# Optimization experiments

Measured on AMD Instinct MI355X. Metric: run time of the kernel, lower is better.

The kernel has to match this reference:

```python
"""Hybrid YOCO-style decoder trunk.

Layers 0..N_A_LAYERS-1 (self-decoder): pre-RMSNorm -> S5 complex-diagonal state-space mixer
(64 channel groups of 16, each driving one 64-dim complex state, associative scan over
positions, Re(C x) + D u, GELU, GLU) -> residual; pre-RMSNorm -> SwiGLU FFN -> residual.
After the last S5 layer (including its FFN) one shared K/V for multi-head latent attention
is computed (low-rank compressed latent + decoupled rotary key, key QK-norm). Layers
N_A_LAYERS..DEPTH-1 (cross-decoder): pre-RMSNorm -> MLA queries (own low-rank q path,
query QK-norm, rotary) attending causally to the shared K/V -> output projection ->
residual; pre-RMSNorm -> SwiGLU FFN -> residual.

Inputs: x (BATCH, SEQ, D_MODEL) float32, positions (BATCH, SEQ) int32, weights.
Output: (BATCH, SEQ, D_MODEL).
"""
import math
import jax
import jax.numpy as jnp
from jax import lax

D_MODEL = 1024
BATCH = 32
SEQ = 2048
DEPTH = 4

N_A_LAYERS = max(1, DEPTH // 2)
N_B_LAYERS = DEPTH - N_A_LAYERS

SSM_GROUP = 16
SSM_GROUPS = D_MODEL // SSM_GROUP
SSM_STATE = 64
STEP_MIN = 1e-3
STEP_MAX = 1e-1

N_HEADS = 16
QK_NOPE_DIM = 64
QK_ROPE_DIM = 32
QK_DIM = QK_NOPE_DIM + QK_ROPE_DIM
V_DIM = 64
Q_LORA_RANK = 384
KV_LORA_RANK = 256
ROPE_THETA = 10000.0
Q_BLOCK = 128

D_FF = -(-8 * D_MODEL // (3 * 256)) * 256

EPS = 1e-6
NEG_INF = -1e30


def rms_norm(x, gain):
    xf = x.astype(jnp.float32)
    y = xf * lax.rsqrt(jnp.mean(xf * xf, axis=-1, keepdims=True) + EPS)
    return (y * gain.astype(jnp.float32)).astype(x.dtype)


def swiglu_ffn(h, w_gate_up, w_down):
    gate, up = jnp.split(h @ w_gate_up, 2, axis=-1)
    return (jax.nn.silu(gate) * up) @ w_down


def cmul(ar, ai, br, bi):
    return ar * br - ai * bi, ar * bi + ai * br


def s5_mixer(h, w_in, lam_re, lam_im, log_step, b_re, b_im, c_re, c_im, d_skip, w_glu):
    bsz, seq, _ = h.shape
    f32 = jnp.float32
    u = (h @ w_in).reshape(bsz, seq, SSM_GROUPS, SSM_GROUP).astype(f32)
    step = jnp.exp(log_step.astype(f32))[:, None]
    lr, li = lam_re.astype(f32), lam_im.astype(f32)
    decay = jnp.exp(lr * step)
    a_re, a_im = decay * jnp.cos(li * step), decay * jnp.sin(li * step)
    den = lr * lr + li * li
    f_re = ((a_re - 1.0) * lr + a_im * li) / den
    f_im = (a_im * lr - (a_re - 1.0) * li) / den
    br, bi = cmul(f_re[..., None], f_im[..., None], b_re.astype(f32), b_im.astype(f32))
    cr, ci = c_re.astype(f32), c_im.astype(f32)

    def combine(e_i, e_j):
        ar_i, ai_i, xr_i, xi_i = e_i
        ar_j, ai_j, xr_j, xi_j = e_j
        ar, ai = cmul(ar_j, ai_j, ar_i, ai_i)
        xr, xi = cmul(ar_j, ai_j, xr_i, xi_i)
        return ar, ai, xr + xr_j, xi + xi_j

    def scan_sequence(u_seq):
        bu_re = jnp.einsum('gnk,lgk->lgn', br, u_seq)
        bu_im = jnp.einsum('gnk,lgk->lgn', bi, u_seq)
        ar_seq = jnp.broadcast_to(a_re, bu_re.shape)
        ai_seq = jnp.broadcast_to(a_im, bu_im.shape)
        _, _, xr, xi = lax.associative_scan(combine, (ar_seq, ai_seq, bu_re, bu_im), axis=0)
        return jnp.einsum('gkn,lgn->lgk', cr, xr) - jnp.einsum('gkn,lgn->lgk', ci, xi)

    y = lax.map(scan_sequence, u)
    y = y + d_skip.astype(f32).reshape(SSM_GROUPS, SSM_GROUP) * u
    z = jax.nn.gelu(y.reshape(bsz, seq, D_MODEL)).astype(h.dtype)
    val, gate = jnp.split(z @ w_glu, 2, axis=-1)
    return val * jax.nn.sigmoid(gate)


def rope_tables(positions):
    inv_freq = ROPE_THETA ** (-jnp.arange(0, QK_ROPE_DIM, 2, dtype=jnp.float32) / QK_ROPE_DIM)
    ang = positions.astype(jnp.float32)[..., None] * inv_freq
    return jnp.cos(ang), jnp.sin(ang)


def apply_rope(x, cos, sin):
    x1, x2 = jnp.split(x.astype(jnp.float32), 2, axis=-1)
    return jnp.concatenate([x1 * cos - x2 * sin, x1 * sin + x2 * cos], axis=-1).astype(x.dtype)


def mla_shared_kv(h, w_kv_a, kv_a_norm, w_kv_b, k_nope_norm, k_rope_norm, cos, sin):
    bsz, seq, _ = h.shape
    ckv = h @ w_kv_a
    c_kv = rms_norm(ckv[..., :KV_LORA_RANK], kv_a_norm)
    k_rope = apply_rope(rms_norm(ckv[..., KV_LORA_RANK:], k_rope_norm), cos, sin)
    kv = (c_kv @ w_kv_b).reshape(bsz, seq, N_HEADS, QK_NOPE_DIM + V_DIM)
    k_nope = rms_norm(kv[..., :QK_NOPE_DIM], k_nope_norm)
    v = kv[..., QK_NOPE_DIM:]
    k_rope = jnp.broadcast_to(k_rope[:, :, None, :], (bsz, seq, N_HEADS, QK_ROPE_DIM))
    k = jnp.concatenate([k_nope, k_rope], axis=-1)
    return k.transpose(0, 2, 1, 3), v.transpose(0, 2, 1, 3)


def mla_queries(h, w_q_a, q_a_norm, w_q_b, q_nope_norm, q_rope_norm, cos, sin):
    bsz, seq, _ = h.shape
    c_q = rms_norm(h @ w_q_a, q_a_norm)
    q = (c_q @ w_q_b).reshape(bsz, seq, N_HEADS, QK_DIM)
    q_nope = rms_norm(q[..., :QK_NOPE_DIM], q_nope_norm)
    q_rope = apply_rope(rms_norm(q[..., QK_NOPE_DIM:], q_rope_norm),
                        cos[:, :, None, :], sin[:, :, None, :])
    return jnp.concatenate([q_nope, q_rope], axis=-1).transpose(0, 2, 1, 3)


def causal_block_attention(q, k, v):
    bsz, n_heads, seq, dk = q.shape
    dv = v.shape[-1]
    n_blocks = seq // Q_BLOCK
    q_blocks = q.reshape(bsz, n_heads, n_blocks, Q_BLOCK, dk).transpose(2, 0, 1, 3, 4)
    scale = 1.0 / math.sqrt(dk)
    key_pos = jnp.arange(seq)

    def one_block(args):
        q_blk, blk_idx = args
        s = jnp.einsum('bhqd,bhkd->bhqk', q_blk, k).astype(jnp.float32) * scale
        query_pos = blk_idx * Q_BLOCK + jnp.arange(Q_BLOCK)
        s = jnp.where(key_pos[None, :] <= query_pos[:, None], s, NEG_INF)
        p = jax.nn.softmax(s, axis=-1).astype(v.dtype)
        return jnp.einsum('bhqk,bhkd->bhqd', p, v)

    o = lax.map(one_block, (q_blocks, jnp.arange(n_blocks)))
    return o.transpose(1, 2, 0, 3, 4).reshape(bsz, n_heads, seq, dv)


def setup_inputs(seed: int = 0) -> dict:
    key = jax.random.key(seed)
    ks = jax.random.split(key, 32)
    f32 = jnp.float32

    def dense(k, shape, fan_in):
        return jax.random.normal(k, shape, f32) * fan_in ** -0.5

    def gain(k, shape):
        return 1.0 + 0.02 * jax.random.normal(k, shape, f32)

    na, nb = N_A_LAYERS, N_B_LAYERS
    g, n, kk = SSM_GROUPS, SSM_STATE, SSM_GROUP
    x = jax.random.normal(ks[0], (BATCH, SEQ, D_MODEL), f32)
    positions = (jnp.arange(SEQ, dtype=jnp.int32)[None, :]
                 + jax.random.randint(ks[1], (BATCH, 1), 0, SEQ, dtype=jnp.int32))
    mix_norm = gain(ks[2], (DEPTH, D_MODEL))
    ffn_norm = gain(ks[3], (DEPTH, D_MODEL))
    ffn_w_gate_up = dense(ks[4], (DEPTH, D_MODEL, 2 * D_FF), D_MODEL)
    ffn_w_down = dense(ks[5], (DEPTH, D_FF, D_MODEL), D_FF)
    ssm_w_in = dense(ks[6], (na, D_MODEL, D_MODEL), D_MODEL)
    ssm_lambda_re = -0.5 + 0.01 * jax.random.normal(ks[7], (na, g, n), f32)
    ssm_lambda_im = (jnp.pi * jnp.arange(n, dtype=f32)
                     + 0.01 * jax.random.normal(ks[8], (na, g, n), f32))
    ssm_log_step = jax.random.uniform(ks[9], (na, g), f32,
                                      minval=math.log(STEP_MIN), maxval=math.log(STEP_MAX))
    ssm_b_re = dense(ks[10], (na, g, n, kk), 2 * kk)
    ssm_b_im = dense(ks[11], (na, g, n, kk), 2 * kk)
    ssm_c_re = dense(ks[12], (na, g, kk, n), 2 * n)
    ssm_c_im = dense(ks[13], (na, g, kk, n), 2 * n)
    ssm_d = jax.random.normal(ks[14], (na, D_MODEL), f32)
    ssm_w_glu = dense(ks[15], (na, D_MODEL, 2 * D_MODEL), D_MODEL)
    kv_in_norm = gain(ks[16], (D_MODEL,))
    mla_w_kv_a = dense(ks[17], (D_MODEL, KV_LORA_RANK + QK_ROPE_DIM), D_MODEL)
    mla_kv_a_norm = gain(ks[18], (KV_LORA_RANK,))
    mla_w_kv_b = dense(ks[19], (KV_LORA_RANK, N_HEADS * (QK_NOPE_DIM + V_DIM)), KV_LORA_RANK)
    mla_k_nope_norm = gain(ks[20], (QK_NOPE_DIM,))
    mla_k_rope_norm = gain(ks[21], (QK_ROPE_DIM,))
    mla_w_q_a = dense(ks[22], (nb, D_MODEL, Q_LORA_RANK), D_MODEL)
    mla_q_a_norm = gain(ks[23], (nb, Q_LORA_RANK))
    mla_w_q_b = dense(ks[24], (nb, Q_LORA_RANK, N_HEADS * QK_DIM), Q_LORA_RANK)
    mla_q_nope_norm = gain(ks[25], (nb, QK_NOPE_DIM))
    mla_q_rope_norm = gain(ks[26], (nb, QK_ROPE_DIM))
    mla_w_o = dense(ks[27], (nb, N_HEADS * V_DIM, D_MODEL), N_HEADS * V_DIM)
    return {
        'x': x, 'positions': positions,
        'mix_norm': mix_norm, 'ffn_norm': ffn_norm,
        'ffn_w_gate_up': ffn_w_gate_up, 'ffn_w_down': ffn_w_down,
        'ssm_w_in': ssm_w_in, 'ssm_lambda_re': ssm_lambda_re, 'ssm_lambda_im': ssm_lambda_im,
        'ssm_log_step': ssm_log_step, 'ssm_b_re': ssm_b_re, 'ssm_b_im': ssm_b_im,
        'ssm_c_re': ssm_c_re, 'ssm_c_im': ssm_c_im, 'ssm_d': ssm_d, 'ssm_w_glu': ssm_w_glu,
        'kv_in_norm': kv_in_norm, 'mla_w_kv_a': mla_w_kv_a, 'mla_kv_a_norm': mla_kv_a_norm,
        'mla_w_kv_b': mla_w_kv_b, 'mla_k_nope_norm': mla_k_nope_norm,
        'mla_k_rope_norm': mla_k_rope_norm,
        'mla_w_q_a': mla_w_q_a, 'mla_q_a_norm': mla_q_a_norm, 'mla_w_q_b': mla_w_q_b,
        'mla_q_nope_norm': mla_q_nope_norm, 'mla_q_rope_norm': mla_q_rope_norm,
        'mla_w_o': mla_w_o,
    }


def reference(x, positions, mix_norm, ffn_norm, ffn_w_gate_up, ffn_w_down,
              ssm_w_in, ssm_lambda_re, ssm_lambda_im, ssm_log_step, ssm_b_re, ssm_b_im,
              ssm_c_re, ssm_c_im, ssm_d, ssm_w_glu,
              kv_in_norm, mla_w_kv_a, mla_kv_a_norm, mla_w_kv_b, mla_k_nope_norm,
              mla_k_rope_norm, mla_w_q_a, mla_q_a_norm, mla_w_q_b, mla_q_nope_norm,
              mla_q_rope_norm, mla_w_o):
    bsz, seq, _ = x.shape
    cos, sin = rope_tables(positions)
    k_shared, v_shared = None, None
    for layer in range(DEPTH):
        h = rms_norm(x, mix_norm[layer])
        if layer < N_A_LAYERS:
            i = layer
            x = x + s5_mixer(h, ssm_w_in[i], ssm_lambda_re[i], ssm_lambda_im[i], ssm_log_step[i],
                             ssm_b_re[i], ssm_b_im[i], ssm_c_re[i], ssm_c_im[i], ssm_d[i],
                             ssm_w_glu[i])
        else:
            j = layer - N_A_LAYERS
            if j == 0:
                k_shared, v_shared = mla_shared_kv(rms_norm(x, kv_in_norm), mla_w_kv_a,
                                                   mla_kv_a_norm, mla_w_kv_b, mla_k_nope_norm,
                                                   mla_k_rope_norm, cos, sin)
            q = mla_queries(h, mla_w_q_a[j], mla_q_a_norm[j], mla_w_q_b[j],
                            mla_q_nope_norm[j], mla_q_rope_norm[j], cos, sin)
            o = causal_block_attention(q, k_shared, v_shared)
            o = o.transpose(0, 2, 1, 3).reshape(bsz, seq, N_HEADS * V_DIM)
            x = x + o @ mla_w_o[j]
        x = x + swiglu_ffn(rms_norm(x, ffn_norm[layer]), ffn_w_gate_up[layer], ffn_w_down[layer])
    return x
```

## Files before the change

kernel.hip:

```cpp
#include <hip/hip_runtime.h>
#include <hip/hip_cooperative_groups.h>
#include <cstdio>
#include <cstdint>
namespace cg = cooperative_groups;

#define LAS __attribute__((address_space(3)))
typedef unsigned short bf16_t;
typedef short bf16x8 __attribute__((ext_vector_type(8)));
typedef float f32x4 __attribute__((ext_vector_type(4)));
typedef float f32x16 __attribute__((ext_vector_type(16)));
typedef unsigned u32x4 __attribute__((ext_vector_type(4)));
typedef unsigned u32x2 __attribute__((ext_vector_type(2)));
typedef float f32x2_t __attribute__((ext_vector_type(2)));
typedef __bf16 bf16x2_t __attribute__((ext_vector_type(2)));

constexpr int T = 65536, DM = 1024, SEQ = 2048, NB = 32, FF = 2816, NH = 16;
constexpr float EPS = 1e-6f;
constexpr float QSCALE = 0.14724444f;

constexpr size_t MiB = 1u << 20;
constexpr size_t WS_WIN = 0, WS_WGLU = 4 * MiB, WS_WGU = 12 * MiB, WS_WDN = 56 * MiB, WS_WQKVA = 78 * MiB, WS_WQA3 = 80 * MiB,
                 WS_WQB = 81 * MiB, WS_WKVB = 84 * MiB, WS_WO = 85 * MiB, WS_BTY = 90 * MiB, WS_BTP = 114 * MiB, WS_AC = 130 * MiB,
                 WS_ROPE = 131 * MiB, WS_SLOT = 139 * MiB, WS_SLOT2 = 147 * MiB, WS_XB = 155 * MiB,
                 WS_KF = 283 * MiB, WS_VT = 475 * MiB, WS_R = 603 * MiB, WS_END = 1024 * MiB;
constexpr size_t WS_BAR = 130 * MiB + 512 * 1024, WS_BAR_BYTES = 16384;
constexpr size_t WS_AG = 283 * MiB, WS_WST = 475 * MiB, WS_Z = 603 * MiB;
constexpr size_t WS_FFA = WS_R, WS_KVRAW = WS_R, WS_QRAW = WS_R, WS_O = WS_R + 196 * MiB, WS_QKVA = WS_R + 300 * MiB;

enum { I_X = 0, I_POS, I_MIXN, I_FFNN, I_WGU, I_WDN, I_SWIN, I_LRE, I_LIM, I_LSTEP, I_BRE, I_BIM, I_CRE, I_CIM, I_SD, I_SGLU,
       I_KVINN, I_WKVA, I_KVAN, I_WKVB, I_KNOPEN, I_KROPEN, I_WQA, I_QAN, I_WQB, I_QNOPEN, I_QROPEN, I_WO, N_IN };

__device__ __forceinline__ int opq_v(int v) { asm volatile("" : "+v"(v)); return v; }
__device__ __forceinline__ int opq_s(int v) { asm volatile("" : "+s"(v)); return v; }
__device__ __forceinline__ int lane_id_opq() { unsigned z = 0u; asm volatile("" : "+v"(z)); return (int)__builtin_amdgcn_mbcnt_hi(~0u, __builtin_amdgcn_mbcnt_lo(~0u, z)); }
__device__ __forceinline__ unsigned cvtpk(float lo, float hi) { f32x2_t v = {lo, hi}; bf16x2_t b = __builtin_convertvector(v, bf16x2_t); return __builtin_bit_cast(unsigned, b); }
__device__ __forceinline__ float bflo(unsigned w) { return __uint_as_float(w << 16); }
__device__ __forceinline__ float bfhi(unsigned w) { return __uint_as_float(w & 0xffff0000u); }
__device__ __forceinline__ float sigmoidf_(float x) { return __builtin_amdgcn_rcpf(1.0f + __builtin_amdgcn_exp2f(-1.4426950408889634f * x)); }
__device__ __forceinline__ float gelu_tanh(float x) { const float u = 1.5957691216057308f * (x + 0.044715f * x * x * x); return x * sigmoidf_(u); }

namespace pg8 {
constexpr int BM = 256, BK = 64, HALF = 128, HTB = HALF * BK * 2, STAGE_BYTES = 8 * HTB, NXCD = 8, WGM = 8;
__host__ __device__ __forceinline__ int lds_byte(int r, int c) { const int st = (r >> 4) * 2 + (c >> 5), rr = r & 15, cc = c & 31, ob = rr * 64 + cc * 2; return st * 1024 + (ob ^ (((ob >> 9) & 1) << 5)); }
__host__ __device__ __forceinline__ void stage_rc(int b, int& R, int& C) { const int st = b / 1024, sb = b % 1024, swz = sb ^ (((sb >> 9) & 1) << 5); R = (st >> 1) * 16 + swz / 64; C = (st & 1) * 32 + (swz % 64) / 2; }
__host__ __device__ __forceinline__ int perm32(int rho) { const int n = rho >> 4, i = rho & 15; return 8 * (i >> 2) + 4 * n + (i & 3); }

struct Unit { int pm, pn, pg; };
struct Gemm { const bf16_t* A; const bf16_t* Bt; int K, lda, ldb; long gsA, gsB; };

struct Sched {
    int nM, nN, nwg, nG, G, c;
    __device__ void init(int M, int N, int nG_, int G_, int c_) { nM = M / BM; nN = N / BM; nwg = nM * nN; nG = nG_; G = G_; c = c_; }
    __device__ bool next(int i, Unit& u) const {
        const long L = (long)i * G + c; if (L >= (long)nwg * nG) return false;
        u.pg = (int)(L / nwg); int wgid = (int)(L % nwg);
        { const int q = nwg / NXCD, r = nwg % NXCD, xcd = wgid % NXCD, off = wgid / NXCD; wgid = (xcd < r ? xcd * (q + 1) : r * (q + 1) + (xcd - r) * q) + off; }
        const int nig = WGM * nN, gid = wgid / nig, fm = gid * WGM, gsz = (nM - fm) < WGM ? (nM - fm) : WGM;
        u.pm = fm + ((wgid % nig) % gsz); u.pn = (wgid % nig) / gsz; return true;
    }
};

template <class Epi, bool ALIGN_EPI>
__device__ __forceinline__ void gemm_phase(LAS unsigned char* lds, const Gemm g, const Sched& S, const Epi& E, int tid_in) {
    int tid_ = tid_in; asm volatile("" : "+v"(tid_));
    const int tid = tid_, wid = __builtin_amdgcn_readfirstlane(tid >> 6), lane = tid & 63, wr = wid >> 2, wc = wid & 3, fr = lane & 15, fq = lane >> 4;
    const int K = g.K, nt = K / BK;
    unsigned voffA[2], voffB[2];
#pragma unroll
    for (int i = 0; i < 2; ++i) { int R, C; stage_rc(tid * 16 + i * 8192, R, C); const int Rb = (R & ~31) + perm32(R & 31);
        voffA[i] = (unsigned)(R * g.lda + C) * 2u; voffB[i] = (unsigned)(Rb * g.ldb + C) * 2u; }
    const size_t kstep = (size_t)(BK * 2);
    const size_t hsA = (size_t)HALF * g.lda * 2, hsB = (size_t)HALF * g.ldb * 2;
    const size_t tsA = 2 * hsA, tsB = 2 * hsB;
    const unsigned ldsw = (unsigned)wid * 1024u;
    const int aoff = lds_byte(wr * 64 + fr, fq * 8), boff = lds_byte(wc * 32 + fr, fq * 8);
#define PG8_SA(b, h) (((b) * 2 + (h)) * HTB)
#define PG8_SB(b, h) ((4 + (b) * 2 + (h)) * HTB)
#define PG8_STAGE(bufoff, gbase, voff) do { _Pragma("unroll") for (int _i = 0; _i < 2; ++_i) \
        __builtin_amdgcn_global_load_lds((const unsigned*)((const char*)(gbase) + (voff)[_i]), (LAS unsigned*)(lds + (bufoff) + ldsw + _i * 8192), 16, 0, 0); } while (0)
#define PG8_LDA(dst, b, h) do { _Pragma("unroll") for (int m = 0; m < 4; ++m) _Pragma("unroll") for (int k = 0; k < 2; ++k) dst[m][k] = *(const LAS bf16x8*)(lds + PG8_SA(b, h) + aoff + m * 2048 + k * 1024); } while (0)
#define PG8_LDB(dst, b, h) do { _Pragma("unroll") for (int n = 0; n < 2; ++n) _Pragma("unroll") for (int k = 0; k < 2; ++k) dst[n][k] = *(const LAS bf16x8*)(lds + PG8_SB(b, h) + boff + n * 2048 + k * 1024); } while (0)
#define PG8_MMA(ai, bj, At, Bt) do { __builtin_amdgcn_s_setprio(1); _Pragma("unroll") for (int m = 0; m < 4; ++m) _Pragma("unroll") for (int n = 0; n < 2; ++n) _Pragma("unroll") for (int k = 0; k < 2; ++k) \
        acc[ai][bj][m][n] = __builtin_amdgcn_mfma_f32_16x16x32_bf16(Bt[n][k], At[m][k], acc[ai][bj][m][n], 0, 0, 0); __builtin_amdgcn_s_setprio(0); } while (0)
#define PG8_WAIT_V(n) asm volatile("s_waitcnt vmcnt(" #n ")" ::: "memory")
#define PG8_WAIT_L(n) asm volatile("s_waitcnt lgkmcnt(" #n ")" ::: "memory")
#define PG8_BAR __builtin_amdgcn_s_barrier()
#define PG8_SCHED __builtin_amdgcn_sched_barrier(0)
    Unit cur, nxt; int ui = 0;
    if (!S.next(0, cur)) return;
    f32x4 acc[2][2][4][2];
#pragma unroll
    for (int a = 0; a < 2; ++a)
#pragma unroll
        for (int b = 0; b < 2; ++b)
#pragma unroll
            for (int m = 0; m < 4; ++m)
#pragma unroll
                for (int n = 0; n < 2; ++n) acc[a][b][m][n] = (f32x4){0.f, 0.f, 0.f, 0.f};
    bf16x8 At[4][2], B0[2][2], B1[2][2];
    const char* cA = (const char*)(g.A + (size_t)cur.pg * g.gsA) + (size_t)cur.pm * tsA;
    const char* cB = (const char*)(g.Bt + (size_t)cur.pg * g.gsB) + (size_t)cur.pn * tsB;
    PG8_STAGE(PG8_SB(0, 0), cB, voffB); PG8_STAGE(PG8_SB(0, 1), cB + hsB, voffB); PG8_STAGE(PG8_SA(0, 0), cA, voffA); PG8_STAGE(PG8_SA(0, 1), cA + hsA, voffA);
    if (wr == 1) PG8_BAR;
    PG8_WAIT_V(2); PG8_BAR;
    PG8_STAGE(PG8_SB(1, 0), cB + kstep, voffB); PG8_STAGE(PG8_SA(1, 0), cA + kstep, voffA); PG8_STAGE(PG8_SB(1, 1), cB + hsB + kstep, voffB);
    PG8_WAIT_V(6); PG8_BAR;
    for (;;) {
        const bool has_next = S.next(ui + 1, nxt);
        const char* nA = has_next ? (const char*)(g.A + (size_t)nxt.pg * g.gsA) + (size_t)nxt.pm * tsA : cA;
        const char* nB = has_next ? (const char*)(g.Bt + (size_t)nxt.pg * g.gsB) + (size_t)nxt.pn * tsB : cB;
        for (int t = 0; t < nt; t += 2) {
            const bool last = (t == nt - 2);
            const char* a1 = cA + (size_t)(t + 1) * kstep;
            const char* a2 = last ? nA : cA + (size_t)(t + 2) * kstep; const char* b2 = last ? nB : cB + (size_t)(t + 2) * kstep;
            const char* a3 = a2 + kstep; const char* b3 = b2 + kstep;
            PG8_LDB(B0, 0, 0); PG8_LDB(B1, 0, 1); PG8_SCHED; PG8_LDA(At, 0, 0); PG8_STAGE(PG8_SA(1, 1), a1 + hsA, voffA);
            PG8_WAIT_V(8); PG8_WAIT_L(0); PG8_BAR; PG8_MMA(0, 0, At, B0); PG8_MMA(0, 1, At, B1); PG8_BAR; PG8_SCHED;
            PG8_LDA(At, 0, 1); PG8_STAGE(PG8_SB(0, 0), b2, voffB); PG8_STAGE(PG8_SB(0, 1), b2 + hsB, voffB); PG8_STAGE(PG8_SA(0, 0), a2, voffA);
            PG8_WAIT_V(8); PG8_WAIT_L(0); PG8_BAR; PG8_MMA(1, 0, At, B0); PG8_MMA(1, 1, At, B1); PG8_BAR; PG8_SCHED;
            PG8_LDB(B0, 1, 0); PG8_LDB(B1, 1, 1); PG8_SCHED; PG8_LDA(At, 1, 0); PG8_STAGE(PG8_SA(0, 1), a2 + hsA, voffA);
            PG8_WAIT_V(8); PG8_WAIT_L(0); PG8_BAR; PG8_MMA(0, 0, At, B0); PG8_MMA(0, 1, At, B1); PG8_BAR; PG8_SCHED;
            PG8_LDA(At, 1, 1); PG8_STAGE(PG8_SB(1, 0), b3, voffB); PG8_STAGE(PG8_SB(1, 1), b3 + hsB, voffB); PG8_STAGE(PG8_SA(1, 0), a3, voffA);
            PG8_WAIT_V(8); PG8_WAIT_L(0); PG8_BAR; PG8_MMA(1, 0, At, B0); PG8_MMA(1, 1, At, B1); PG8_BAR; PG8_SCHED;
        }
        if constexpr (ALIGN_EPI) { if (wr == 0) PG8_BAR; }
        E(acc, cur, wr, wc, fr, fq);
        if (!has_next) break;
#pragma unroll
        for (int a = 0; a < 2; ++a)
#pragma unroll
            for (int b = 0; b < 2; ++b)
#pragma unroll
                for (int m = 0; m < 4; ++m)
#pragma unroll
                    for (int n = 0; n < 2; ++n) acc[a][b][m][n] = (f32x4){0.f, 0.f, 0.f, 0.f};
        cur = nxt; cA = nA; cB = nB; ++ui;
        if constexpr (ALIGN_EPI) { if (wr == 1) PG8_BAR; }
    }
    PG8_WAIT_V(0);
    if constexpr (!ALIGN_EPI) { if (wr == 0) PG8_BAR; }
    PG8_BAR;
#undef PG8_SA
#undef PG8_SB
#undef PG8_STAGE
#undef PG8_LDA
#undef PG8_LDB
#undef PG8_MMA
#undef PG8_WAIT_V
#undef PG8_WAIT_L
#undef PG8_BAR
#undef PG8_SCHED
}

struct RowScale {
    const float* slots; int s0, npf; float inv_n;
    __device__ __forceinline__ float get(int row, int fq) const {
        const float* p = slots + (size_t)row * 32 + s0 + fq * npf; float s = 0.f;
        for (int i = 0; i < npf; ++i) s += p[i];
        s += __shfl_xor(s, 16); s += __shfl_xor(s, 32);
        return rsqrtf(s * inv_n + EPS);
    }
};
__device__ __forceinline__ float ssq8(const f32x4& a, const f32x4& b) { return (a[0] * a[0] + a[1] * a[1]) + (a[2] * a[2] + a[3] * a[3]) + (b[0] * b[0] + b[1] * b[1]) + (b[2] * b[2] + b[3] * b[3]); }
__device__ __forceinline__ u32x4 pack8(const f32x4& a, const f32x4& b) { u32x4 w; w.x = cvtpk(a[0], a[1]); w.y = cvtpk(a[2], a[3]); w.z = cvtpk(b[0], b[1]); w.w = cvtpk(b[2], b[3]); return w; }

template <int MODE, bool SSQ> struct EpiScaleBf16 {
    bf16_t* O; int ldc; RowScale rs; float* ssq;
    __device__ __forceinline__ void operator()(const f32x4 (&acc)[2][2][4][2], const Unit& u, int wr, int wc, int fr, int fq) const {
        { const int l_ = lane_id_opq(); fr = l_ & 15; fq = l_ >> 4; }
        const int row0 = u.pm * BM + wr * 64 + fr, colb = u.pn * BM + wc * 32 + 8 * fq;
#pragma unroll
        for (int ai = 0; ai < 2; ++ai)
#pragma unroll
            for (int m = 0; m < 4; ++m) { const int row = row0 + ai * HALF + m * 16; const float r = rs.get(row, fq);
#pragma unroll
                for (int bj = 0; bj < 2; ++bj) { const int col = colb + bj * HALF; const f32x4 v0 = acc[ai][bj][m][0] * r, v1 = acc[ai][bj][m][1] * r;
                    bf16_t* p = (MODE == 0) ? O + (size_t)row * ldc + col : O + ((size_t)(col >> 4) * 4096 + (row >> 4)) * 384 + (row & 15) * 16 + (col & 15);
                    *(u32x4*)p = pack8(v0, v1);
                    if (SSQ) { float s = ssq8(v0, v1); s += __shfl_xor(s, 16); s += __shfl_xor(s, 32); if (fq == 0) ssq[(size_t)row * 32 + (u.pn * 2 + bj) * 4 + wc] = s; } }
                asm volatile("" ::: "memory"); }
    }
};
template <bool GLU> struct EpiRes {
    float* xout; bf16_t* xb; float* ssq; bool wf32;
    __device__ __forceinline__ void operator()(const f32x4 (&acc)[2][2][4][2], const Unit& u, int wr, int wc, int fr, int fq) const {
        { const int l_ = lane_id_opq(); fr = l_ & 15; fq = l_ >> 4; }
        const int row0 = u.pm * BM + wr * 64 + fr;
#pragma unroll
        for (int ai = 0; ai < 2; ++ai)
#pragma unroll
            for (int m = 0; m < 4; ++m) { const int row = row0 + ai * HALF + m * 16;
#pragma unroll
                for (int bj = 0; bj < (GLU ? 1 : 2); ++bj) { f32x4 v0, v1; int col, slot;
                    if (GLU) { col = u.pn * HALF + wc * 32 + 8 * fq; slot = u.pn * 4 + wc;
#pragma unroll
                        for (int e = 0; e < 4; ++e) { v0[e] = acc[ai][0][m][0][e] * sigmoidf_(acc[ai][1][m][0][e]); v1[e] = acc[ai][0][m][1][e] * sigmoidf_(acc[ai][1][m][1][e]); }
                    } else { col = u.pn * BM + bj * HALF + wc * 32 + 8 * fq; slot = (u.pn * 2 + bj) * 4 + wc; v0 = acc[ai][bj][m][0]; v1 = acc[ai][bj][m][1]; }
                    const size_t p = (size_t)row * DM + col; const u32x4 xw = *(const u32x4*)(xb + p);
                    const f32x4 x0 = (f32x4){bflo(xw.x), bfhi(xw.x), bflo(xw.y), bfhi(xw.y)} + v0, x1 = (f32x4){bflo(xw.z), bfhi(xw.z), bflo(xw.w), bfhi(xw.w)} + v1;
                    if (wf32) { *(f32x4*)(xout + p) = x0; *(f32x4*)(xout + p + 4) = x1; }
                    *(u32x4*)(xb + p) = pack8(x0, x1);
                    float s = ssq8(x0, x1); s += __shfl_xor(s, 16); s += __shfl_xor(s, 32); if (fq == 0) ssq[(size_t)row * 32 + slot] = s; }
                asm volatile("" ::: "memory"); }
    }
};
struct EpiSwiGLU {
    bf16_t* O; RowScale rs;
    __device__ __forceinline__ void operator()(const f32x4 (&acc)[2][2][4][2], const Unit& u, int wr, int wc, int fr, int fq) const {
        { const int l_ = lane_id_opq(); fr = l_ & 15; fq = l_ >> 4; }
        const int row0 = u.pm * BM + wr * 64 + fr, col = u.pn * HALF + wc * 32 + 8 * fq;
#pragma unroll
        for (int ai = 0; ai < 2; ++ai)
#pragma unroll
            for (int m = 0; m < 4; ++m) { const int row = row0 + ai * HALF + m * 16; const float r = rs.get(row, fq); f32x4 v0, v1;
#pragma unroll
                for (int e = 0; e < 4; ++e) { const float g0 = acc[ai][0][m][0][e] * r, g1 = acc[ai][0][m][1][e] * r;
                    v0[e] = g0 * sigmoidf_(g0) * (acc[ai][1][m][0][e] * r); v1[e] = g1 * sigmoidf_(g1) * (acc[ai][1][m][1][e] * r); }
                *(u32x4*)(O + (size_t)row * FF + col) = pack8(v0, v1); asm volatile("" ::: "memory"); }
    }
};
struct EpiSsmP {
    float* W;
    __device__ __forceinline__ void operator()(const f32x4 (&acc)[2][2][4][2], const Unit& u, int wr, int wc, int fr, int fq) const {
        { const int l_ = lane_id_opq(); fr = l_ & 15; fq = l_ >> 4; }
        const int row0 = u.pm * BM + wr * 64 + fr;
#pragma unroll
        for (int ai = 0; ai < 2; ++ai)
#pragma unroll
            for (int m = 0; m < 4; ++m) { const int row = row0 + ai * HALF + m * 16; float* p = W + ((size_t)u.pg * 4096 + row) * 128 + wc * 32 + 8 * fq;
                *(f32x4*)p = acc[ai][0][m][0]; *(f32x4*)(p + 4) = acc[ai][0][m][1]; }
    }
};
struct EpiSsmY {
    const bf16_t* Ag; const float* dskip; bf16_t* z;
    __device__ __forceinline__ void operator()(const f32x4 (&acc)[2][2][4][2], const Unit& u, int wr, int wc, int fr, int fq) const {
        { const int l_ = lane_id_opq(); fr = l_ & 15; fq = l_ >> 4; }
        const int row0 = u.pm * BM + wr * 64 + fr, k0 = (fq & 1) * 8;
#pragma unroll
        for (int ai = 0; ai < 2; ++ai)
#pragma unroll
            for (int m = 0; m < 4; ++m) { const int row = row0 + ai * HALF + m * 16;
#pragma unroll
                for (int bj = 0; bj < 2; ++bj) { const int col = bj * HALF + wc * 32 + 8 * fq, t = col >> 4;
                    const u32x4 uw = *(const u32x4*)(Ag + ((size_t)u.pg * 4096 + row) * 384 + col);
                    const f32x4 d0 = *(const f32x4*)(dskip + u.pg * 16 + k0), d1 = *(const f32x4*)(dskip + u.pg * 16 + k0 + 4);
                    f32x4 y0 = acc[ai][bj][m][0], y1 = acc[ai][bj][m][1];
                    y0[0] += d0[0] * bflo(uw.x); y0[1] += d0[1] * bfhi(uw.x); y0[2] += d0[2] * bflo(uw.y); y0[3] += d0[3] * bfhi(uw.y);
                    y1[0] += d1[0] * bflo(uw.z); y1[1] += d1[1] * bfhi(uw.z); y1[2] += d1[2] * bflo(uw.w); y1[3] += d1[3] * bfhi(uw.w);
#pragma unroll
                    for (int e = 0; e < 4; ++e) { y0[e] = gelu_tanh(y0[e]); y1[e] = gelu_tanh(y1[e]); }
                    *(u32x4*)(z + ((size_t)row * 16 + t) * DM + u.pg * 16 + k0) = pack8(y0, y1); asm volatile("" ::: "memory"); } }
    }
};
struct EpiHead {
    bf16_t* O; RowScale rs; const float* gn; const float* gr; const float* rc; const float* rsn; float osc;
    __device__ __forceinline__ void operator()(const f32x4 (&acc)[2][2][4][2], const Unit& u, int wr, int wc, int fr, int fq) const {
        { const int l_ = lane_id_opq(); fr = l_ & 15; fq = l_ >> 4; }
        const int row0 = u.pm * BM + wr * 64 + fr;
        if (u.pn < 4) { const int h = 4 * u.pn + wc;
#pragma unroll
            for (int ai = 0; ai < 2; ++ai)
#pragma unroll
                for (int m = 0; m < 4; ++m) { const int row = row0 + ai * HALF + m * 16; const float r = rs.get(row, fq);
                    const f32x4 a0 = acc[ai][0][m][0] * r, a1 = acc[ai][0][m][1] * r, b0 = acc[ai][1][m][0] * r, b1 = acc[ai][1][m][1] * r;
                    float s = ssq8(a0, a1) + ssq8(b0, b1); s += __shfl_xor(s, 16); s += __shfl_xor(s, 32);
                    const float rh = rsqrtf(s * (1.0f / 64) + EPS) * osc;
                    bf16_t* p = O + (size_t)row * 1536 + h * 96 + 8 * fq;
                    { const f32x4 g0 = *(const f32x4*)(gn + 8 * fq), g1 = *(const f32x4*)(gn + 8 * fq + 4); *(u32x4*)p = pack8(a0 * g0 * rh, a1 * g1 * rh); }
                    { const f32x4 g0 = *(const f32x4*)(gn + 32 + 8 * fq), g1 = *(const f32x4*)(gn + 32 + 8 * fq + 4); *(u32x4*)(p + 32) = pack8(b0 * g0 * rh, b1 * g1 * rh); }
                    asm volatile("" ::: "memory"); }
        } else { const int h = 8 * (u.pn - 4) + 2 * wc + (fq >> 1), i0 = (fq & 1) * 8;
#pragma unroll
            for (int ai = 0; ai < 2; ++ai)
#pragma unroll
                for (int m = 0; m < 4; ++m) { const int row = row0 + ai * HALF + m * 16; const float r = rs.get(row, fq);
                    f32x4 x1a = acc[ai][0][m][0] * r, x1b = acc[ai][0][m][1] * r, x2a = acc[ai][1][m][0] * r, x2b = acc[ai][1][m][1] * r;
                    float s = ssq8(x1a, x1b) + ssq8(x2a, x2b); s += __shfl_xor(s, 16);
                    const float rh = rsqrtf(s * (1.0f / 32) + EPS);
                    x1a = x1a * *(const f32x4*)(gr + i0) * rh; x1b = x1b * *(const f32x4*)(gr + i0 + 4) * rh; x2a = x2a * *(const f32x4*)(gr + 16 + i0) * rh; x2b = x2b * *(const f32x4*)(gr + 16 + i0 + 4) * rh;
                    const f32x4 ca = *(const f32x4*)(rc + (size_t)row * 16 + i0) * osc, cb = *(const f32x4*)(rc + (size_t)row * 16 + i0 + 4) * osc, sa = *(const f32x4*)(rsn + (size_t)row * 16 + i0) * osc, sb = *(const f32x4*)(rsn + (size_t)row * 16 + i0 + 4) * osc;
                    bf16_t* p = O + (size_t)row * 1536 + h * 96 + 64 + i0;
                    *(u32x4*)p = pack8(x1a * ca - x2a * sa, x1b * cb - x2b * sb);
                    *(u32x4*)(p + 16) = pack8(x1a * sa + x2a * ca, x1b * sb + x2b * cb);
                    asm volatile("" ::: "memory"); }
        }
    }
};
struct EpiVt {
    bf16_t* Vt; const float* slots2;
    __device__ __forceinline__ void operator()(const f32x4 (&acc)[2][2][4][2], const Unit& u, int wr, int wc, int fr, int fq) const {
        { const int l_ = lane_id_opq(); fr = l_ & 15; fq = l_ >> 4; }
        const int row0 = u.pm * BM + wr * 64 + fr;
#pragma unroll
        for (int bj = 0; bj < 2; ++bj) { const int tok0 = u.pn * BM + bj * HALF + wc * 32 + 8 * fq, b = tok0 >> 11, l = tok0 & 2047;
            float rt[8];
#pragma unroll
            for (int e = 0; e < 8; ++e) { const float* p = slots2 + (size_t)(tok0 + e) * 32 + 12; const f32x4 a = *(const f32x4*)p, b2 = *(const f32x4*)(p + 4);
                rt[e] = rsqrtf(((a[0] + a[1]) + (a[2] + a[3]) + (b2[0] + b2[1]) + (b2[2] + b2[3])) * (1.0f / 256) + EPS);
                if ((e & 1) == 1) asm volatile("" ::: "memory"); }
#pragma unroll
            for (int ai = 0; ai < 2; ++ai)
#pragma unroll
                for (int m = 0; m < 4; ++m) { const int row = row0 + ai * HALF + m * 16;
                    f32x4 v0 = acc[ai][bj][m][0], v1 = acc[ai][bj][m][1];
#pragma unroll
                    for (int e = 0; e < 4; ++e) { v0[e] *= rt[e]; v1[e] *= rt[4 + e]; }
                    *(u32x4*)(Vt + ((size_t)(b * 1024 + row)) * SEQ + l) = pack8(v0, v1); }
            asm volatile("" ::: "memory"); }
    }
};
}

struct Args { const float* in[N_IN]; float* out; unsigned char* ws; int ph_lo, ph_hi; };

__device__ __forceinline__ void sincos_rev(double rev, float& sn, float& cs) {
    const double fr = rev - rint(rev); const double q = rint(4.0 * fr); const double y = fr - 0.25 * q; const double x = 6.283185307179586 * y, x2 = x * x;
    const double s = x * (1.0 + x2 * (-1.0 / 6 + x2 * (1.0 / 120 + x2 * (-1.0 / 5040 + x2 * (1.0 / 362880 + x2 * (-1.0 / 39916800 + x2 * (1.0 / 6227020800.0)))))));
    const double c = 1.0 + x2 * (-0.5 + x2 * (1.0 / 24 + x2 * (-1.0 / 720 + x2 * (1.0 / 40320 + x2 * (-1.0 / 3628800 + x2 * (1.0 / 479001600.0 + x2 * (-1.0 / 87178291200.0)))))));
    const int qi = ((int)q) & 3;
    const double ss = (qi == 0) ? s : (qi == 1) ? c : (qi == 2) ? -s : -c;
    const double cc = (qi == 0) ? c : (qi == 1) ? -s : (qi == 2) ? -c : s;
    sn = (float)ss; cs = (float)cc;
}

__device__ __forceinline__ void tr_item(const float* W, int K, int N, const float* gain, bf16_t* dst, int ldk, int mode, int H, int drow0, LAS float* scr, int item, int lane) {
    const int nblk = N / 32, kb = item / nblk, nb = item % nblk, k0 = 64 * kb, n0 = 32 * nb;
#pragma unroll 8
    for (int i = 0; i < 32; ++i) { const int kk = 2 * i + (lane >> 5); float v = W[(size_t)(k0 + kk) * N + n0 + (lane & 31)]; if (gain) v *= gain[k0 + kk]; scr[kk * 33 + (lane & 31)] = v; }
    asm volatile("s_waitcnt lgkmcnt(0)" ::: "memory");
    int drow, extra16 = 0;
    if (mode == 0) drow = drow0 + n0;
    else if (mode == 1) { const int half = n0 / H, j = n0 % H; drow = drow0 + (j / 128) * 256 + half * 128 + (j % 128); }
    else if (mode == 2) { const int h = n0 / 128, part = (n0 % 128) / 32;
        drow = (part < 2) ? (h / 4) * 256 + part * 128 + (h % 4) * 32 : 1024 + h * 64 + (part - 2) * 32; }
    else { const int h = n0 / 96, part = (n0 % 96) / 32;
        if (part < 2) drow = (h / 4) * 256 + part * 128 + (h % 4) * 32; else { drow = 1024 + (h / 8) * 256 + ((h % 8) / 2) * 32 + (h % 2) * 16; extra16 = 112; } }
    const int c = lane & 7;
#pragma unroll
    for (int j = 0; j < 4; ++j) { const int n = (lane >> 3) + 8 * j; const LAS float* s = scr + (8 * c) * 33 + n;
        u32x4 o; o.x = cvtpk(s[0 * 33], s[1 * 33]); o.y = cvtpk(s[2 * 33], s[3 * 33]); o.z = cvtpk(s[4 * 33], s[5 * 33]); o.w = cvtpk(s[6 * 33], s[7 * 33]);
        *(u32x4*)(dst + (size_t)(drow + n + (n >= 16 ? extra16 : 0)) * ldk + k0 + 8 * c) = o; }
    asm volatile("s_waitcnt lgkmcnt(0)" ::: "memory");
}

__device__ __forceinline__ void ssm_precompute(const Args& a, LAS unsigned char* lds, int job, int tid_in) {
    const int tid = opq_v(tid_in), i = job >> 6, g = job & 63, ig = i * 64 + g;
    LAS float* apr = (LAS float*)lds;
    LAS float* api = apr + 17 * 64;
    LAS float* bbr = api + 17 * 64;
    LAS float* bbi = bbr + 1024;
    LAS float* ccr = bbi + 1024;
    LAS float* cci = ccr + 1024;
    LAS float* kern = cci + 1024;
    const float* lam_re = a.in[I_LRE] + (size_t)ig * 64; const float* lam_im = a.in[I_LIM] + (size_t)ig * 64;
    const double step = exp((double)a.in[I_LSTEP][ig]);
    __syncthreads();
    for (int idx = tid; idx < 17 * 64; idx += 512) { const int d = idx >> 6, n = idx & 63;
        const double lr = (double)lam_re[n], li = (double)lam_im[n];
        const double mag = exp(lr * step * d); float sn, cs; sincos_rev(li * step * d * 0.15915494309189535, sn, cs);
        apr[idx] = (float)(mag * cs); api[idx] = (float)(mag * sn); }
    for (int idx = tid; idx < 1024; idx += 512) { ccr[idx] = a.in[I_CRE][(size_t)ig * 1024 + idx]; cci[idx] = a.in[I_CIM][(size_t)ig * 1024 + idx]; }
    __syncthreads();
    for (int idx = tid; idx < 1024; idx += 512) { const int n = idx >> 4;
        const float lr = lam_re[n], li = lam_im[n], are = apr[64 + n], aim = api[64 + n], den = lr * lr + li * li;
        const float fre = ((are - 1.0f) * lr + aim * li) / den, fim = (aim * lr - (are - 1.0f) * li) / den;
        const float br = a.in[I_BRE][(size_t)ig * 1024 + idx], bi = a.in[I_BIM][(size_t)ig * 1024 + idx];
        bbr[idx] = fre * br - fim * bi; bbi[idx] = fre * bi + fim * br; }
    __syncthreads();
    for (int idx = tid; idx < 4096; idx += 512) { const int d = idx >> 8, k = (idx >> 4) & 15, kp = idx & 15; float s = 0.f;
        for (int n = 0; n < 64; ++n) { const float pr = apr[d * 64 + n], pi = api[d * 64 + n], br = bbr[n * 16 + kp], bi = bbi[n * 16 + kp];
            const float tr = pr * br - pi * bi, ti = pr * bi + pi * br; s += ccr[k * 64 + n] * tr - cci[k * 64 + n] * ti; }
        kern[idx] = s; }
    __syncthreads();
    bf16_t* bty = (bf16_t*)(a.ws + WS_BTY) + (size_t)ig * 256 * 384;
    for (int idx = tid; idx < 256 * 384; idx += 512) { const int row = idx / 384, col = idx % 384, t = row >> 4, k = row & 15; float v;
        if (col < 256) { const int j = col >> 4, kp = col & 15; v = (j <= t) ? kern[(t - j) * 256 + k * 16 + kp] : 0.f; }
        else if (col < 320) { const int n = col - 256; v = ccr[k * 64 + n] * apr[(t + 1) * 64 + n] - cci[k * 64 + n] * api[(t + 1) * 64 + n]; }
        else { const int n = col - 320; v = -(ccr[k * 64 + n] * api[(t + 1) * 64 + n] + cci[k * 64 + n] * apr[(t + 1) * 64 + n]); }
        bty[idx] = (bf16_t)(cvtpk(v, 0.f) & 0xffffu); }
    bf16_t* btp = (bf16_t*)(a.ws + WS_BTP) + (size_t)ig * 256 * 256;
    for (int idx = tid; idx < 256 * 256; idx += 512) { const int row = idx >> 8, col = idx & 255, j = col >> 4, kp = col & 15; float v = 0.f;
        if (row < 128) { const int n = row & 63; const float pr = apr[(15 - j) * 64 + n], pi = api[(15 - j) * 64 + n], br = bbr[n * 16 + kp], bi = bbi[n * 16 + kp];
            v = (row < 64) ? (pr * br - pi * bi) : (pr * bi + pi * br); }
        btp[idx] = (bf16_t)(cvtpk(v, 0.f) & 0xffffu); }
    float* ac = (float*)(a.ws + WS_AC) + (size_t)ig * 128;
    if (tid < 64) { ac[tid] = apr[16 * 64 + tid]; ac[64 + tid] = api[16 * 64 + tid]; }
    __syncthreads();
}

__device__ __forceinline__ void phase_setup(const Args& a, LAS unsigned char* lds, int tid_in) {
    const int tid = opq_v(tid_in), lane = tid & 63, wave = tid >> 6, G = opq_s(gridDim.x), bx = opq_s(blockIdx.x);
    for (int job = bx; job < 128; job += G) ssm_precompute(a, lds, job, tid_in);
    __syncthreads();
    LAS float* scr = (LAS float*)(lds + wave * 8448);
    const int gw = bx * 8 + wave, NGW = G * 8;
    unsigned char* ws = a.ws;
    constexpr int I_GU = 16 * 176, I_DN = 44 * 32, I_IN = 16 * 32, I_GL = 16 * 64, I_QA = 16 * 12, I_KVA = 16 * 9, I_QB = 6 * 48, I_KVB = 4 * 64, I_O = 16 * 32;
    constexpr int NITEMS = 4 * I_GU + 4 * I_DN + 2 * I_IN + 2 * I_GL + 2 * I_QA + I_KVA + 2 * I_QB + I_KVB + 2 * I_O;
    for (int it = gw; it < NITEMS; it += NGW) {
        int r = it;
        if (r < 4 * I_GU) { const int l = r / I_GU; tr_item(a.in[I_WGU] + (size_t)l * DM * 2 * FF, DM, 2 * FF, a.in[I_FFNN] + l * DM, (bf16_t*)(ws + WS_WGU) + (size_t)l * 2 * FF * DM, DM, 1, FF, 0, scr, r % I_GU, lane); continue; } r -= 4 * I_GU;
        if (r < 4 * I_DN) { const int l = r / I_DN; tr_item(a.in[I_WDN] + (size_t)l * FF * DM, FF, DM, nullptr, (bf16_t*)(ws + WS_WDN) + (size_t)l * DM * FF, FF, 0, 1, 0, scr, r % I_DN, lane); continue; } r -= 4 * I_DN;
        if (r < 2 * I_IN) { const int l = r / I_IN; tr_item(a.in[I_SWIN] + (size_t)l * DM * DM, DM, DM, a.in[I_MIXN] + l * DM, (bf16_t*)(ws + WS_WIN) + (size_t)l * DM * DM, DM, 0, 1, 0, scr, r % I_IN, lane); continue; } r -= 2 * I_IN;
        if (r < 2 * I_GL) { const int l = r / I_GL; tr_item(a.in[I_SGLU] + (size_t)l * DM * 2 * DM, DM, 2 * DM, nullptr, (bf16_t*)(ws + WS_WGLU) + (size_t)l * 2 * DM * DM, DM, 1, DM, 0, scr, r % I_GL, lane); continue; } r -= 2 * I_GL;
        if (r < I_QA) { tr_item(a.in[I_WQA], DM, 384, a.in[I_MIXN] + 2 * DM, (bf16_t*)(ws + WS_WQKVA), DM, 0, 1, 0, scr, r, lane); continue; } r -= I_QA;
        if (r < I_QA) { tr_item(a.in[I_WQA] + (size_t)DM * 384, DM, 384, a.in[I_MIXN] + 3 * DM, (bf16_t*)(ws + WS_WQA3), DM, 0, 1, 0, scr, r, lane); continue; } r -= I_QA;
        if (r < I_KVA) { tr_item(a.in[I_WKVA], DM, 288, a.in[I_KVINN], (bf16_t*)(ws + WS_WQKVA), DM, 0, 1, 384, scr, r, lane); continue; } r -= I_KVA;
        if (r < 2 * I_QB) { const int l = r / I_QB; tr_item(a.in[I_WQB] + (size_t)l * 384 * 1536, 384, 1536, a.in[I_QAN] + l * 384, (bf16_t*)(ws + WS_WQB) + (size_t)l * 1536 * 384, 384, 3, 1, 0, scr, r % I_QB, lane); continue; } r -= 2 * I_QB;
        if (r < I_KVB) { tr_item(a.in[I_WKVB], 256, 2048, a.in[I_KVAN], (bf16_t*)(ws + WS_WKVB), 256, 2, 1, 0, scr, r, lane); continue; } r -= I_KVB;
        { const int l = r / I_O; tr_item(a.in[I_WO] + (size_t)l * DM * DM, DM, DM, nullptr, (bf16_t*)(ws + WS_WO) + (size_t)l * DM * DM, DM, 0, 1, 0, scr, r % I_O, lane); }
    }
    { const int gt = bx * 512 + tid, NT_ = G * 512;
      u32x4* p0 = (u32x4*)((bf16_t*)(ws + WS_WQKVA) + (size_t)672 * DM); for (int i = gt; i < 96 * DM / 8; i += NT_) p0[i] = (u32x4){0u, 0u, 0u, 0u};
      u32x4* p1 = (u32x4*)((bf16_t*)(ws + WS_WQA3) + (size_t)384 * DM); for (int i = gt; i < 128 * DM / 8; i += NT_) p1[i] = (u32x4){0u, 0u, 0u, 0u};
      float* rc = (float*)(ws + WS_ROPE); float* rsn = rc + (size_t)T * 16; const int* pos = (const int*)a.in[I_POS];
      for (int i = gt; i < T * 16; i += NT_) { const int tok = i >> 4, f = i & 15; double inv = 1.0; for (int q = 0; q < f; ++q) inv *= 0.5623413251903491;
          float sn, cs; sincos_rev((double)pos[tok] * inv * 0.15915494309189535, sn, cs); rc[i] = cs; rsn[i] = sn; } }
    { const float* x = a.in[I_X]; bf16_t* xb = (bf16_t*)(ws + WS_XB); float* slots = (float*)(ws + WS_SLOT);
      for (int row = gw; row < T; row += NGW) { const f32x4* xr = (const f32x4*)(x + (size_t)row * DM) + lane; float s = 0.f;
#pragma unroll
          for (int j = 0; j < 4; ++j) { const f32x4 v = xr[64 * j]; s += (v[0] * v[0] + v[1] * v[1]) + (v[2] * v[2] + v[3] * v[3]);
              u32x2 w; w.x = cvtpk(v[0], v[1]); w.y = cvtpk(v[2], v[3]); *((u32x2*)(xb + (size_t)row * DM) + lane + 64 * j) = w; }
          s += __shfl_xor(s, 1); if ((lane & 1) == 0) slots[(size_t)row * 32 + (lane >> 1)] = s; } }
}

__device__ __forceinline__ void phase_scan(const Args& a, int layer, int tid_in) {
    const float* W = (const float*)(a.ws + WS_WST); bf16_t* Ag = (bf16_t*)(a.ws + WS_AG); const float* ac = (const float*)(a.ws + WS_AC) + (size_t)layer * 64 * 128;
    const int NTH = opq_s(gridDim.x) * 512;
    for (int gt = opq_s(blockIdx.x) * 512 + opq_v(tid_in); gt < NB * 64 * 64; gt += NTH) {
        const int n = gt & 63, g = (gt >> 6) & 63, b = gt >> 12;
        const float ar = ac[g * 128 + n], ai = ac[g * 128 + 64 + n]; float sr = 0.f, si = 0.f;
        const size_t row0 = (size_t)g * 4096 + (size_t)b * 128;
        const float* w = W + row0 * 128 + n; bf16_t* o = Ag + row0 * 384 + 256 + n;
#pragma unroll 8
        for (int m = 0; m < 128; ++m) { const float wr_ = w[(size_t)m * 128], wi_ = w[(size_t)m * 128 + 64];
            o[(size_t)m * 384] = (bf16_t)(cvtpk(sr, 0.f) & 0xffffu); o[(size_t)m * 384 + 64] = (bf16_t)(cvtpk(si, 0.f) & 0xffffu);
            const float nr = ar * sr - ai * si + wr_, ni = ar * si + ai * sr + wi_; sr = nr; si = ni; }
    }
}

__device__ __forceinline__ void phase_krope(const Args& a, int tid_in) {
    unsigned char* ws = a.ws;
    const bf16_t* qkva = (const bf16_t*)(ws + WS_QKVA); const float* slots2 = (const float*)(ws + WS_SLOT2);
    bf16_t* Kf = (bf16_t*)(ws + WS_KF); const float* rc = (const float*)(ws + WS_ROPE); const float* rsn = rc + (size_t)T * 16;
    const float* gkr = a.in[I_KROPEN];
    const int NTH = opq_s(gridDim.x) * 512;
    for (int gt = opq_s(blockIdx.x) * 512 + opq_v(tid_in); gt < T * 4; gt += NTH) { const int tok = gt >> 2, qd = gt & 3;
        const u32x2 w1 = *(const u32x2*)(qkva + (size_t)tok * 768 + 640 + 4 * qd), w2 = *(const u32x2*)(qkva + (size_t)tok * 768 + 656 + 4 * qd);
        const float r = rsqrtf(slots2[(size_t)tok * 32 + 20] * (1.0f / 32) + EPS);
        const float x1[4] = {bflo(w1.x), bfhi(w1.x), bflo(w1.y), bfhi(w1.y)}, x2[4] = {bflo(w2.x), bfhi(w2.x), bflo(w2.y), bfhi(w2.y)}; float o1[4], o2[4];
#pragma unroll
        for (int e = 0; e < 4; ++e) { const int i = 4 * qd + e; const float a1 = x1[e] * r * gkr[i], a2 = x2[e] * r * gkr[16 + i], c = rc[(size_t)tok * 16 + i], s = rsn[(size_t)tok * 16 + i];
            o1[e] = a1 * c - a2 * s; o2[e] = a1 * s + a2 * c; }
        u32x2 p1, p2; p1.x = cvtpk(o1[0], o1[1]); p1.y = cvtpk(o1[2], o1[3]); p2.x = cvtpk(o2[0], o2[1]); p2.y = cvtpk(o2[2], o2[3]);
#pragma unroll
        for (int h = 0; h < NH; ++h) { *(u32x2*)(Kf + (size_t)tok * 1536 + h * 96 + 64 + 4 * qd) = p1; *(u32x2*)(Kf + (size_t)tok * 1536 + h * 96 + 80 + 4 * qd) = p2; } }
}

__device__ __forceinline__ int crow(int r, int hi) { return (r & 3) + 8 * (r >> 2) + 4 * hi; }
constexpr int AT_KROW = 208, AT_KBUF = 64 * AT_KROW, AT_VROW = 136, AT_VBUF = 64 * AT_VROW, AT_VOFF = 2 * AT_KBUF;
template <bool FIXED>
__device__ __forceinline__ void attn_unit(LAS unsigned char* lds, const bf16_t* Q, const bf16_t* Kf, const bf16_t* Vt, bf16_t* O, int b, int h, int qb, int tid_in, float negB) {
    const int tid = opq_v(tid_in), lane = tid & 63, r32 = lane & 31, hi = lane >> 5; const int wid = __builtin_amdgcn_readfirstlane(tid >> 6);
    const int q0 = qb * 256; const size_t rowbase = (size_t)b * SEQ;
    const int qabs = q0 + wid * 32 + r32;
    bf16x8 qf[6];
    { const bf16_t* qp = Q + (rowbase + qabs) * 1536 + h * 96 + hi * 8;
#pragma unroll
      for (int s = 0; s < 6; ++s) qf[s] = *(const bf16x8*)(qp + 16 * s); }
    const int NT_ = (q0 + 256) / 64;
    const int kr0 = tid / 12, kp0 = tid % 12, kr1 = (512 + tid) / 12, kp1 = (512 + tid) % 12; const bool k2 = tid < 256;
    const bf16_t* kg0 = Kf + (rowbase + kr0) * 1536 + h * 96 + kp0 * 8;
    const bf16_t* kg1 = Kf + (rowbase + kr1) * 1536 + h * 96 + kp1 * 8;
    const int kl0 = kr0 * AT_KROW + kp0 * 16, kl1 = kr1 * AT_KROW + kp1 * 16;
    const int vd = tid >> 3, vp = tid & 7;
    const bf16_t* vg = Vt + ((size_t)(b * NH + h) * 64 + vd) * SEQ + vp * 8;
    const int vl = AT_VOFF + vd * AT_VROW + vp * 16;
    u32x4 kreg0, kreg1 = (u32x4){0u, 0u, 0u, 0u}, vreg;
    kreg0 = *(const u32x4*)kg0; if (k2) kreg1 = *(const u32x4*)kg1; vreg = *(const u32x4*)vg;
    *(LAS u32x4*)(lds + kl0) = kreg0; if (k2) *(LAS u32x4*)(lds + kl1) = kreg1;
    *(LAS u32x2*)(lds + vl) = (u32x2){vreg.x, vreg.y}; *(LAS u32x2*)(lds + vl + 8) = (u32x2){vreg.z, vreg.w};
    __syncthreads();
    float m_run = -1e30f, l_run = 0.f; f32x16 o0, o1, cinit;
#pragma unroll
    for (int r = 0; r < 16; ++r) { o0[r] = 0.f; o1[r] = 0.f; cinit[r] = FIXED ? negB : 0.f; }
    for (int t = 0; t < NT_; ++t) {
        const bool pre = (t + 1 < NT_);
        if (pre) { kreg0 = *(const u32x4*)(kg0 + (size_t)(t + 1) * 64 * 1536); if (k2) kreg1 = *(const u32x4*)(kg1 + (size_t)(t + 1) * 64 * 1536); vreg = *(const u32x4*)(vg + (t + 1) * 64); }
        const int kv0 = t * 64;
        if (kv0 <= q0 + wid * 32 + 31) {
            const LAS unsigned char* kb = lds + (t & 1) * AT_KBUF + r32 * AT_KROW + hi * 16;
            const LAS unsigned char* vb = lds + AT_VOFF + (t & 1) * AT_VBUF + r32 * AT_VROW + hi * 8;
            f32x16 s0, s1;
            { bf16x8 kf[12];
#pragma unroll
              for (int s = 0; s < 6; ++s) { kf[2 * s] = *(const LAS bf16x8*)(kb + s * 32); kf[2 * s + 1] = *(const LAS bf16x8*)(kb + 32 * AT_KROW + s * 32); }
              asm volatile("s_waitcnt lgkmcnt(0)" ::: "memory"); __builtin_amdgcn_sched_barrier(0);
#pragma unroll
              for (int s = 0; s < 6; ++s) { s0 = __builtin_amdgcn_mfma_f32_32x32x16_bf16(kf[2 * s], qf[s], s == 0 ? cinit : s0, 0, 0, 0); s1 = __builtin_amdgcn_mfma_f32_32x32x16_bf16(kf[2 * s + 1], qf[s], s == 0 ? cinit : s1, 0, 0, 0); } }
            __builtin_amdgcn_sched_barrier(0);
            u32x2 vf[16];
#pragma unroll
            for (int s = 0; s < 4; ++s) { vf[4 * s] = *(const LAS u32x2*)(vb + s * 32); vf[4 * s + 1] = *(const LAS u32x2*)(vb + s * 32 + 16);
                vf[4 * s + 2] = *(const LAS u32x2*)(vb + 32 * AT_VROW + s * 32); vf[4 * s + 3] = *(const LAS u32x2*)(vb + 32 * AT_VROW + s * 32 + 16); }
            if (kv0 + 63 > q0 + wid * 32) {
#pragma unroll
                for (int r = 0; r < 16; ++r) { const int kv = kv0 + crow(r, hi); if (kv > qabs) s0[r] = -1e30f; if (kv + 32 > qabs) s1[r] = -1e30f; }
            }
            if (FIXED) {
                float ps = 0.f;
#pragma unroll
                for (int r = 0; r < 16; ++r) { s0[r] = __builtin_amdgcn_exp2f(s0[r]); s1[r] = __builtin_amdgcn_exp2f(s1[r]); ps += s0[r] + s1[r]; }
                l_run += ps;
            } else {
                float mx = fmaxf(s0[0], s1[0]);
#pragma unroll
                for (int r = 1; r < 16; ++r) mx = fmaxf(mx, fmaxf(s0[r], s1[r]));
                mx = fmaxf(mx, __shfl_xor(mx, 32));
                const float m_new = fmaxf(m_run, mx), alpha = __builtin_amdgcn_exp2f(m_run - m_new); m_run = m_new;
                float ps = 0.f;
#pragma unroll
                for (int r = 0; r < 16; ++r) { s0[r] = __builtin_amdgcn_exp2f(s0[r] - m_new); s1[r] = __builtin_amdgcn_exp2f(s1[r] - m_new); ps += s0[r] + s1[r]; }
                l_run = l_run * alpha + ps;
#pragma unroll
                for (int r = 0; r < 16; ++r) { o0[r] *= alpha; o1[r] *= alpha; }
            }
            bf16x8 pk[4];
#pragma unroll
            for (int s = 0; s < 4; ++s) { u32x4 w;
#pragma unroll
                for (int e = 0; e < 4; ++e) { const int r = 8 * (s & 1) + 2 * e; w[e] = (s < 2) ? cvtpk(s0[r], s0[r + 1]) : cvtpk(s1[r], s1[r + 1]); }
                pk[s] = __builtin_bit_cast(bf16x8, w); }
            asm volatile("s_waitcnt lgkmcnt(0)" ::: "memory"); __builtin_amdgcn_sched_barrier(0);
#pragma unroll
            for (int s = 0; s < 4; ++s) {
                { const u32x4 w = (u32x4){vf[4 * s].x, vf[4 * s].y, vf[4 * s + 1].x, vf[4 * s + 1].y}; o0 = __builtin_amdgcn_mfma_f32_32x32x16_bf16(__builtin_bit_cast(bf16x8, w), pk[s], o0, 0, 0, 0); }
                { const u32x4 w = (u32x4){vf[4 * s + 2].x, vf[4 * s + 2].y, vf[4 * s + 3].x, vf[4 * s + 3].y}; o1 = __builtin_amdgcn_mfma_f32_32x32x16_bf16(__builtin_bit_cast(bf16x8, w), pk[s], o1, 0, 0, 0); }
            }
        }
        if (pre) { const int bo = ((t + 1) & 1); *(LAS u32x4*)(lds + bo * AT_KBUF + kl0) = kreg0; if (k2) *(LAS u32x4*)(lds + bo * AT_KBUF + kl1) = kreg1;
            *(LAS u32x2*)(lds + bo * AT_VBUF + vl) = (u32x2){vreg.x, vreg.y}; *(LAS u32x2*)(lds + bo * AT_VBUF + vl + 8) = (u32x2){vreg.z, vreg.w}; }
        __syncthreads();
    }
    const float lt = l_run + __shfl_xor(l_run, 32), inv = 1.0f / lt;
    bf16_t* op = O + (rowbase + qabs) * DM + h * 64 + 4 * hi;
#pragma unroll
    for (int g = 0; g < 4; ++g) { u32x2 w; w.x = cvtpk(o0[4 * g] * inv, o0[4 * g + 1] * inv); w.y = cvtpk(o0[4 * g + 2] * inv, o0[4 * g + 3] * inv); *(u32x2*)(op + 8 * g) = w;
        u32x2 w2; w2.x = cvtpk(o1[4 * g] * inv, o1[4 * g + 1] * inv); w2.y = cvtpk(o1[4 * g + 2] * inv, o1[4 * g + 3] * inv); *(u32x2*)(op + 32 + 8 * g) = w2; }
}
__device__ __forceinline__ float wave_max(float v) {
#pragma unroll
    for (int o = 1; o < 64; o <<= 1) v = fmaxf(v, __shfl_xor(v, o));
    return v;
}
__device__ __forceinline__ void phase_attn(const Args& a, LAS unsigned char* lds, int tid_in, int j) {
    const bf16_t* Q = (const bf16_t*)(a.ws + WS_QRAW); const bf16_t* Kf = (const bf16_t*)(a.ws + WS_KF); const bf16_t* Vt = (const bf16_t*)(a.ws + WS_VT); bf16_t* O = (bf16_t*)(a.ws + WS_O);
    float B;
    { const int lane = opq_v(tid_in) & 63;
      const float gqn = wave_max(fabsf(a.in[I_QNOPEN][j * 64 + lane])), gkn = wave_max(fabsf(a.in[I_KNOPEN][lane]));
      const float gqr = wave_max(fabsf(a.in[I_QROPEN][j * 32 + (lane & 31)])), gkr = wave_max(fabsf(a.in[I_KROPEN][lane & 31]));
      B = sqrtf(64.f * gqn * gqn + 32.f * gqr * gqr) * sqrtf(64.f * gkn * gkn + 32.f * gkr * gkr) * QSCALE * 1.02f; }
    const bool fixed = (B <= 40.0f);
    const int G = opq_s(gridDim.x), bx = opq_s(blockIdx.x); const int vcu = (G % 8 == 0) ? (bx % 8) * (G / 8) + bx / 8 : bx;
    for (int p = vcu; p < NB * NH * 4; p += G) {
        const int bh = p >> 2, s = p & 3;
        if (fixed) { attn_unit<true>(lds, Q, Kf, Vt, O, bh / NH, bh % NH, 7 - s, tid_in, -B); attn_unit<true>(lds, Q, Kf, Vt, O, bh / NH, bh % NH, s, tid_in, -B); }
        else { attn_unit<false>(lds, Q, Kf, Vt, O, bh / NH, bh % NH, 7 - s, tid_in, 0.f); attn_unit<false>(lds, Q, Kf, Vt, O, bh / NH, bh % NH, s, tid_in, 0.f); }
    }
}

#define XB_TMO      128
#define XB_XCNT(j)  (256  + 64 * (j))
#define XB_XSUB(j)  (1280 + 64 * (j))
#define XB_XGEN(j)  (2304 + 64 * (j))
#define XB_TOP      3328
#define XB_TOPGEN   3392
#define XCD_BAR_WORDS 3456
#define XB_SPIN_CAP (1u << 18)

__device__ __forceinline__ unsigned xb_ld(unsigned* p)              { return __hip_atomic_load(p, __ATOMIC_RELAXED, __HIP_MEMORY_SCOPE_AGENT); }
__device__ __forceinline__ unsigned xb_add(unsigned* p, unsigned v) { return __hip_atomic_fetch_add(p, v, __ATOMIC_RELAXED, __HIP_MEMORY_SCOPE_AGENT); }
__device__ __forceinline__ unsigned xb_xcc_id() { return (unsigned)__builtin_amdgcn_s_getreg((3 << 11) | 20) & 0xFu; }
#define XB_SPIN(cond, bar) do { unsigned _sp = 0; while (cond) { __builtin_amdgcn_s_sleep(1); \
    if ((++_sp & 255u) == 0u) { if (xb_ld(&(bar)[XB_TMO])) break; if (_sp > XB_SPIN_CAP) { atomicAdd(&(bar)[XB_TMO], 1u); break; } } } } while (0)

struct XcdBarrier {
    unsigned* bar; unsigned x;
    volatile LAS unsigned* st;
};

__device__ __forceinline__ XcdBarrier xcd_barrier_post(unsigned* bar, volatile LAS unsigned* st) {
    XcdBarrier b; b.bar = bar; b.x = xb_xcc_id(); b.st = st;
    if (threadIdx.x == 0) (void)xb_add(&bar[XB_XCNT(b.x)], 1u);
    return b;
}
__device__ __forceinline__ void xcd_barrier_complete(unsigned* bar, unsigned x, unsigned& nloc, unsigned& nx) {
    const unsigned G = gridDim.x * gridDim.y * gridDim.z;
    unsigned sum, cnt, mine, sp = 0u;
    for (;;) {
        sum = 0u; cnt = 0u; mine = 0u;
#pragma unroll
        for (unsigned j = 0; j < 16; ++j) { const unsigned c = xb_ld(&bar[XB_XCNT(j)]); sum += c; cnt += (c > 0u) ? 1u : 0u; mine = (j == x) ? c : mine; }
        if (sum == G) break;
        __builtin_amdgcn_s_sleep(1);
        if ((++sp & 255u) == 0u) { if (xb_ld(&bar[XB_TMO])) break; if (sp > XB_SPIN_CAP) { atomicAdd(&bar[XB_TMO], 1u); break; } }
    }
    nloc = mine > 0u ? mine : 1u; nx = cnt > 0u ? cnt : 1u;
}

__device__ __forceinline__ void xcd_barrier(const XcdBarrier& b, int tid_in) {
    asm volatile("s_waitcnt vmcnt(0)" ::: "memory");
    __syncthreads();
    if (tid_in == 0) {
        unsigned* bar = b.bar; asm volatile("" : "+s"(bar));
        __builtin_amdgcn_s_waitcnt(0);
        unsigned nloc = b.st[0], nx = b.st[1];
        if (nloc == 0u) { xcd_barrier_complete(bar, b.x, nloc, nx); b.st[0] = nloc; b.st[1] = nx; }
        const unsigned old = xb_add(&bar[XB_XSUB(b.x)], 1u);
        const unsigned gen = old / nloc;
        if (old + 1u == (gen + 1u) * nloc) {
            __builtin_amdgcn_fence(__ATOMIC_RELEASE, "agent");
            asm volatile("s_waitcnt vmcnt(0)" ::: "memory");
            const unsigned og = xb_add(&bar[XB_TOP], 1u);
            const unsigned tg = og / nx;
            if (og + 1u == (tg + 1u) * nx) xb_add(&bar[XB_TOPGEN], 1u);
            else XB_SPIN(xb_ld(&bar[XB_TOPGEN]) == tg, bar);
            __builtin_amdgcn_fence(__ATOMIC_ACQUIRE, "agent");
            xb_add(&bar[XB_XGEN(b.x)], 1u);
            asm volatile("s_waitcnt vmcnt(0)" ::: "memory");
        } else {
            XB_SPIN(xb_ld(&bar[XB_XGEN(b.x)]) == gen, bar);
            __builtin_amdgcn_fence(__ATOMIC_ACQUIRE, "agent");
            asm volatile("s_waitcnt vmcnt(0)" ::: "memory");
        }
    }
    __syncthreads();
}

#ifndef PHMASK
#define PHMASK 0xFFFFFFFFu
#endif
#define EN(k) (((PHMASK) >> (k)) & 1u)
#ifndef REPMASK
#define REPMASK 0u
#endif
#define REP(k) (((REPMASK) >> (k)) & 1u)
constexpr int LDS_BYTES = 131072 + 256;
#if defined(__HIP_DEVICE_COMPILE__)
typedef const __attribute__((address_space(4))) Args* kargs_t;
#else
typedef const Args* kargs_t;
#endif
__device__ __forceinline__ kargs_t args_ptr() {
    unsigned long long v = (unsigned long long)__builtin_amdgcn_kernarg_segment_ptr(); asm volatile("" : "+s"(v)); return (kargs_t)v;
}
__global__ void __launch_bounds__(512, 2) yoco_fwd(Args a0) {
    extern __shared__ __attribute__((aligned(16))) unsigned char lds_raw[];
    LAS unsigned char* lds = (LAS unsigned char*)lds_raw;
    cg::grid_group grid = cg::this_grid();
    const int G = gridDim.x, bx = blockIdx.x;
    const int s_wid = __builtin_amdgcn_readfirstlane((int)threadIdx.x >> 6);
#define TIDV ((s_wid << 6) | lane_id_opq())
    if (threadIdx.x < 64) ((LAS unsigned*)(lds + 131072))[threadIdx.x] = 0u;
    __syncthreads();
    XcdBarrier xbar = xcd_barrier_post((unsigned*)(a0.ws + WS_BAR), (volatile LAS unsigned*)(lds + 131072));
#define GRID_SYNC() xcd_barrier(xbar, TIDV)
#define PHASE_BEGIN(k) { for (int rep_ = 0; rep_ <= (int)REP(k); ++rep_) { if (rep_) GRID_SYNC(); const Args a = *args_ptr(); unsigned char* ws = a.ws; bf16_t* xb = (bf16_t*)(ws + WS_XB); float* slots = (float*)(ws + WS_SLOT); float* slots2 = (float*)(ws + WS_SLOT2); (void)xb; (void)slots; (void)slots2;
#define PHASE_END   } GRID_SYNC(); }
#define PHASE_END_LAST(cond) } if (cond) GRID_SYNC(); }
    using namespace pg8;
#ifdef EXTRA_SYNCS
    for (int i_ = 0; i_ < EXTRA_SYNCS; ++i_) GRID_SYNC();
#endif
    PHASE_BEGIN(0) phase_setup(a, lds, TIDV); } grid.sync(); }
#pragma unroll 1
    for (int layer = 0; layer < 4; ++layer) {
        if (layer < 2) {
            PHASE_BEGIN(1) { Gemm g{xb, (const bf16_t*)(ws + WS_WIN) + (size_t)layer * DM * DM, DM, DM, DM, 0, 0}; Sched S; S.init(T, DM, 1, opq_s(G), opq_s(bx));
                EpiScaleBf16<1, false> E{(bf16_t*)(ws + WS_AG), 0, RowScale{slots, 0, 8, 1.0f / DM}, nullptr}; gemm_phase<EpiScaleBf16<1, false>, true>(lds, g, S, E, TIDV); } PHASE_END
            PHASE_BEGIN(2) { Gemm g{(const bf16_t*)(ws + WS_AG), (const bf16_t*)(ws + WS_BTP) + (size_t)layer * 64 * 256 * 256, 256, 384, 256, 4096L * 384, 256L * 256}; Sched S; S.init(4096, 256, 64, opq_s(G), opq_s(bx));
                EpiSsmP E{(float*)(ws + WS_WST)}; gemm_phase<EpiSsmP, true>(lds, g, S, E, TIDV); } PHASE_END
            PHASE_BEGIN(3) phase_scan(a, layer, TIDV); PHASE_END
            PHASE_BEGIN(4) { Gemm g{(const bf16_t*)(ws + WS_AG), (const bf16_t*)(ws + WS_BTY) + (size_t)layer * 64 * 256 * 384, 384, 384, 384, 4096L * 384, 256L * 384}; Sched S; S.init(4096, 256, 64, opq_s(G), opq_s(bx));
                EpiSsmY E{(const bf16_t*)(ws + WS_AG), a.in[I_SD] + layer * DM, (bf16_t*)(ws + WS_Z)}; gemm_phase<EpiSsmY, true>(lds, g, S, E, TIDV); } PHASE_END
            PHASE_BEGIN(5) { Gemm g{(const bf16_t*)(ws + WS_Z), (const bf16_t*)(ws + WS_WGLU) + (size_t)layer * 2 * DM * DM, DM, DM, DM, 0, 0}; Sched S; S.init(T, 2 * DM, 1, opq_s(G), opq_s(bx));
                EpiRes<true> E{a.out, xb, slots, false}; gemm_phase<EpiRes<true>, true>(lds, g, S, E, TIDV); } PHASE_END
        } else {
            const int j = layer - 2;
            if (j == 0) {
                PHASE_BEGIN(6) { Gemm g{xb, (const bf16_t*)(ws + WS_WQKVA), DM, DM, DM, 0, 0}; Sched S; S.init(T, 768, 1, opq_s(G), opq_s(bx));
                    EpiScaleBf16<0, true> E{(bf16_t*)(ws + WS_QKVA), 768, RowScale{slots, 0, 8, 1.0f / DM}, slots2}; gemm_phase<EpiScaleBf16<0, true>, true>(lds, g, S, E, TIDV); } PHASE_END
                PHASE_BEGIN(7) { phase_krope(a, TIDV);
                    { Gemm g{(const bf16_t*)(ws + WS_QKVA) + 384, (const bf16_t*)(ws + WS_WKVB), 256, 768, 256, 0, 0}; Sched S; S.init(T, 1024, 1, opq_s(G), opq_s(bx));
                      EpiHead E{(bf16_t*)(ws + WS_KF), RowScale{slots2, 12, 2, 1.0f / 256}, a.in[I_KNOPEN], nullptr, nullptr, nullptr, 1.0f}; gemm_phase<EpiHead, true>(lds, g, S, E, TIDV); }
                    { Gemm g{(const bf16_t*)(ws + WS_WKVB) + (size_t)1024 * 256, (const bf16_t*)(ws + WS_QKVA) + 384, 256, 256, 768, 0, 0}; Sched S; S.init(1024, T, 1, opq_s(G), opq_s(bx));
                      EpiVt E{(bf16_t*)(ws + WS_VT), slots2}; gemm_phase<EpiVt, true>(lds, g, S, E, TIDV); }
                    { Gemm g{(const bf16_t*)(ws + WS_QKVA), (const bf16_t*)(ws + WS_WQB), 384, 768, 384, 0, 0}; Sched S; S.init(T, 1536, 1, opq_s(G), opq_s(bx));
                      EpiHead E{(bf16_t*)(ws + WS_QRAW), RowScale{slots2, 0, 3, 1.0f / 384}, a.in[I_QNOPEN], a.in[I_QROPEN], (const float*)(ws + WS_ROPE), (const float*)(ws + WS_ROPE) + (size_t)T * 16, QSCALE}; gemm_phase<EpiHead, true>(lds, g, S, E, TIDV); } } PHASE_END
            } else {
                PHASE_BEGIN(10) { Gemm g{xb, (const bf16_t*)(ws + WS_WQA3), DM, DM, DM, 0, 0}; Sched S; S.init(T, 512, 1, opq_s(G), opq_s(bx));
                    EpiScaleBf16<0, true> E{(bf16_t*)(ws + WS_QKVA), 512, RowScale{slots, 0, 8, 1.0f / DM}, slots2}; gemm_phase<EpiScaleBf16<0, true>, true>(lds, g, S, E, TIDV); } PHASE_END
                PHASE_BEGIN(11) { Gemm g{(const bf16_t*)(ws + WS_QKVA), (const bf16_t*)(ws + WS_WQB) + (size_t)1536 * 384, 384, 512, 384, 0, 0}; Sched S; S.init(T, 1536, 1, opq_s(G), opq_s(bx));
                    EpiHead E{(bf16_t*)(ws + WS_QRAW), RowScale{slots2, 0, 3, 1.0f / 384}, a.in[I_QNOPEN] + 64, a.in[I_QROPEN] + 32, (const float*)(ws + WS_ROPE), (const float*)(ws + WS_ROPE) + (size_t)T * 16, QSCALE}; gemm_phase<EpiHead, true>(lds, g, S, E, TIDV); } PHASE_END
            }
            PHASE_BEGIN(13) phase_attn(a, lds, TIDV, j); PHASE_END
            PHASE_BEGIN(14) { Gemm g{(const bf16_t*)(ws + WS_O), (const bf16_t*)(ws + WS_WO) + (size_t)j * DM * DM, DM, DM, DM, 0, 0}; Sched S; S.init(T, DM, 1, opq_s(G), opq_s(bx));
                EpiRes<false> E{a.out, xb, slots, false}; gemm_phase<EpiRes<false>, true>(lds, g, S, E, TIDV); } PHASE_END
        }
        PHASE_BEGIN(15) { Gemm g{xb, (const bf16_t*)(ws + WS_WGU) + (size_t)layer * 2 * FF * DM, DM, DM, DM, 0, 0}; Sched S; S.init(T, 2 * FF, 1, opq_s(G), opq_s(bx));
            EpiSwiGLU E{(bf16_t*)(ws + WS_FFA), RowScale{slots, 0, 8, 1.0f / DM}}; gemm_phase<EpiSwiGLU, true>(lds, g, S, E, TIDV); } PHASE_END
        PHASE_BEGIN(16) { Gemm g{(const bf16_t*)(ws + WS_FFA), (const bf16_t*)(ws + WS_WDN) + (size_t)layer * DM * FF, FF, FF, FF, 0, 0}; Sched S; S.init(T, DM, 1, opq_s(G), opq_s(bx));
            EpiRes<false> E{a.out, xb, slots, layer == 3}; gemm_phase<EpiRes<false>, true>(lds, g, S, E, TIDV); } PHASE_END_LAST(layer < 3)
    }
}

extern "C" void kernel_launch(void* const* d_in, const int* in_sizes, int n_in, void* d_out, int out_size, void* d_ws, size_t ws_size, hipStream_t stream) {
    static int grid = 0;
    if (grid == 0) {
        if (n_in != N_IN || out_size != T * DM || ws_size < WS_END) { fprintf(stderr, "kernel_launch: unexpected shapes (n_in %d out %d ws %zu)\n", n_in, out_size, ws_size); grid = -1; return; }
        int dev = 0, cus = 0, per = 0;
        (void)hipGetDevice(&dev); (void)hipDeviceGetAttribute(&cus, hipDeviceAttributeMultiprocessorCount, dev);
        (void)hipFuncSetAttribute((const void*)yoco_fwd, hipFuncAttributeMaxDynamicSharedMemorySize, LDS_BYTES);
        (void)hipOccupancyMaxActiveBlocksPerMultiprocessor(&per, (const void*)yoco_fwd, 512, LDS_BYTES);
        if (per < 1) per = 1;
        grid = cus * per;
        fprintf(stderr, "kernel_launch: grid %d (cus %d x %d)\n", grid, cus, per);
    }
    if (grid < 0) return;
    (void)hipMemsetAsync((unsigned char*)d_ws + WS_BAR, 0, WS_BAR_BYTES, stream);
    Args a{};
    for (int i = 0; i < N_IN; ++i) a.in[i] = (const float*)d_in[i];
    a.out = (float*)d_out; a.ws = (unsigned char*)d_ws; a.ph_lo = 0; a.ph_hi = 1000;
    void* args[] = {&a};
    hipError_t e = hipLaunchCooperativeKernel((const void*)yoco_fwd, dim3(grid), dim3(512), args, LDS_BYTES, stream);
    if (e != hipSuccess) fprintf(stderr, "kernel_launch: cooperative launch failed: %s (grid %d)\n", hipGetErrorString(e), grid);
}
```

Before: 8.246 ms.

## Partition the persistent kernel into eight XCD-local groups with per-group barriers

Splits the 256-workgroup cooperative grid into eight independent groups of 32, one per XCD. Each group owns 8192 tokens, with its own workspace slice, its own barrier block, and local schedules for the SSM and V^T GEMMs, the scan, the K-rope step and attention. The aim is to replace grid-wide synchronisation with cheaper XCD-local barriers, to skip the release fence when only one XCD takes part, and to keep intermediates in that XCD's L2. In exchange the build only runs on a grid of exactly 256 workgroups. Correctness also depends on the global GEMM scheduler mapping rows onto the matching XCD group, and load balance across groups is now fixed.

```diff
diff --git a/kernel.hip b/kernel.hip
--- a/kernel.hip
+++ b/kernel.hip
@@ -23,9 +23,11 @@
                  WS_WQB = 81 * MiB, WS_WKVB = 84 * MiB, WS_WO = 85 * MiB, WS_BTY = 90 * MiB, WS_BTP = 114 * MiB, WS_AC = 130 * MiB,
                  WS_ROPE = 131 * MiB, WS_SLOT = 139 * MiB, WS_SLOT2 = 147 * MiB, WS_XB = 155 * MiB,
                  WS_KF = 283 * MiB, WS_VT = 475 * MiB, WS_R = 603 * MiB, WS_END = 1024 * MiB;
-constexpr size_t WS_BAR = 130 * MiB + 512 * 1024, WS_BAR_BYTES = 16384;
-constexpr size_t WS_AG = 283 * MiB, WS_WST = 475 * MiB, WS_Z = 603 * MiB;
-constexpr size_t WS_FFA = WS_R, WS_KVRAW = WS_R, WS_QRAW = WS_R, WS_O = WS_R + 196 * MiB, WS_QKVA = WS_R + 300 * MiB;
+constexpr size_t WS_BAR = 130 * MiB + 512 * 1024, WS_BAR_GRP = 16384, WS_BAR_BYTES = 8 * WS_BAR_GRP;
+constexpr size_t SLICE0 = 283 * MiB, SLICE = (741 * MiB) / 8, GTOK = 8192;
+constexpr size_t L_KF = 0, L_AG = 0, L_VT = 24 * MiB, L_WST = 24 * MiB, L_R = 40 * MiB, L_FFA = L_R, L_Z = L_R, L_QRAW = L_R, L_O = L_R + 24 * MiB + 512 * 1024, L_QKVA = L_R + 37 * MiB + 512 * 1024;
+__host__ __device__ __forceinline__ size_t voff(int gx, size_t loff, size_t rowbytes) { return SLICE0 + loff + (size_t)gx * (SLICE - GTOK * rowbytes); }
+__host__ __device__ __forceinline__ size_t loff_(int gx, size_t loff) { return SLICE0 + loff + (size_t)gx * SLICE; }
 
 enum { I_X = 0, I_POS, I_MIXN, I_FFNN, I_WGU, I_WDN, I_SWIN, I_LRE, I_LIM, I_LSTEP, I_BRE, I_BIM, I_CRE, I_CIM, I_SD, I_SGLU,
        I_KVINN, I_WKVA, I_KVAN, I_WKVB, I_KNOPEN, I_KROPEN, I_WQA, I_QAN, I_WQB, I_QNOPEN, I_QROPEN, I_WO, N_IN };
@@ -49,9 +51,12 @@
 struct Gemm { const bf16_t* A; const bf16_t* Bt; int K, lda, ldb; long gsA, gsB; };
 
 struct Sched {
-    int nM, nN, nwg, nG, G, c;
-    __device__ void init(int M, int N, int nG_, int G_, int c_) { nM = M / BM; nN = N / BM; nwg = nM * nN; nG = nG_; G = G_; c = c_; }
+    int nM, nN, nwg, nG, G, c, mode;
+    __device__ void init(int M, int N, int nG_, int G_, int c_) { nM = M / BM; nN = N / BM; nwg = nM * nN; nG = nG_; G = G_; c = c_; mode = 0; }
+    __device__ void init_local(int mode_, int c_) { nM = nN = nwg = nG = 1; G = 256; c = c_; mode = mode_; }
     __device__ bool next(int i, Unit& u) const {
+        if (mode == 1) { if (i >= 4) return false; const int j = (c >> 3) + 32 * i; u.pg = j >> 1; u.pm = j & 1; u.pn = 0; return true; }
+        if (mode == 2) { if (i >= 4) return false; const int j = (c >> 3) + 32 * i; u.pg = 0; u.pm = j & 3; u.pn = 32 * (c & 7) + (j >> 2); return true; }
         const long L = (long)i * G + c; if (L >= (long)nwg * nG) return false;
         u.pg = (int)(L / nwg); int wgid = (int)(L % nwg);
         { const int q = nwg / NXCD, r = nwg % NXCD, xcd = wgid % NXCD, off = wgid / NXCD; wgid = (xcd < r ? xcd * (q + 1) : r * (q + 1) + (xcd - r) * q) + off; }
@@ -175,7 +180,7 @@
             for (int m = 0; m < 4; ++m) { const int row = row0 + ai * HALF + m * 16; const float r = rs.get(row, fq);
 #pragma unroll
                 for (int bj = 0; bj < 2; ++bj) { const int col = colb + bj * HALF; const f32x4 v0 = acc[ai][bj][m][0] * r, v1 = acc[ai][bj][m][1] * r;
-                    bf16_t* p = (MODE == 0) ? O + (size_t)row * ldc + col : O + ((size_t)(col >> 4) * 4096 + (row >> 4)) * 384 + (row & 15) * 16 + (col & 15);
+                    bf16_t* p = (MODE == 0) ? O + (size_t)row * ldc + col : O + ((size_t)(col >> 4) * 512 + (row >> 4)) * 384 + (row & 15) * 16 + (col & 15);
                     *(u32x4*)p = pack8(v0, v1);
                     if (SSQ) { float s = ssq8(v0, v1); s += __shfl_xor(s, 16); s += __shfl_xor(s, 32); if (fq == 0) ssq[(size_t)row * 32 + (u.pn * 2 + bj) * 4 + wc] = s; } }
                 asm volatile("" ::: "memory"); }
@@ -227,7 +232,7 @@
 #pragma unroll
         for (int ai = 0; ai < 2; ++ai)
 #pragma unroll
-            for (int m = 0; m < 4; ++m) { const int row = row0 + ai * HALF + m * 16; float* p = W + ((size_t)u.pg * 4096 + row) * 128 + wc * 32 + 8 * fq;
+            for (int m = 0; m < 4; ++m) { const int row = row0 + ai * HALF + m * 16; float* p = W + ((size_t)u.pg * 512 + row) * 128 + wc * 32 + 8 * fq;
                 *(f32x4*)p = acc[ai][0][m][0]; *(f32x4*)(p + 4) = acc[ai][0][m][1]; }
     }
 };
@@ -242,7 +247,7 @@
             for (int m = 0; m < 4; ++m) { const int row = row0 + ai * HALF + m * 16;
 #pragma unroll
                 for (int bj = 0; bj < 2; ++bj) { const int col = bj * HALF + wc * 32 + 8 * fq, t = col >> 4;
-                    const u32x4 uw = *(const u32x4*)(Ag + ((size_t)u.pg * 4096 + row) * 384 + col);
+                    const u32x4 uw = *(const u32x4*)(Ag + ((size_t)u.pg * 512 + row) * 384 + col);
                     const f32x4 d0 = *(const f32x4*)(dskip + u.pg * 16 + k0), d1 = *(const f32x4*)(dskip + u.pg * 16 + k0 + 4);
                     f32x4 y0 = acc[ai][bj][m][0], y1 = acc[ai][bj][m][1];
                     y0[0] += d0[0] * bflo(uw.x); y0[1] += d0[1] * bfhi(uw.x); y0[2] += d0[2] * bflo(uw.y); y0[3] += d0[3] * bfhi(uw.y);
@@ -425,12 +430,12 @@
 }
 
 __device__ __forceinline__ void phase_scan(const Args& a, int layer, int tid_in) {
-    const float* W = (const float*)(a.ws + WS_WST); bf16_t* Ag = (bf16_t*)(a.ws + WS_AG); const float* ac = (const float*)(a.ws + WS_AC) + (size_t)layer * 64 * 128;
-    const int NTH = opq_s(gridDim.x) * 512;
-    for (int gt = opq_s(blockIdx.x) * 512 + opq_v(tid_in); gt < NB * 64 * 64; gt += NTH) {
+    const int bx_ = opq_s(blockIdx.x), gx = bx_ & 7;
+    const float* W = (const float*)(a.ws + loff_(gx, L_WST)); bf16_t* Ag = (bf16_t*)(a.ws + loff_(gx, L_AG)); const float* ac = (const float*)(a.ws + WS_AC) + (size_t)layer * 64 * 128;
+    for (int gt = (bx_ >> 3) * 512 + opq_v(tid_in); gt < 4 * 64 * 64; gt += 32 * 512) {
         const int n = gt & 63, g = (gt >> 6) & 63, b = gt >> 12;
         const float ar = ac[g * 128 + n], ai = ac[g * 128 + 64 + n]; float sr = 0.f, si = 0.f;
-        const size_t row0 = (size_t)g * 4096 + (size_t)b * 128;
+        const size_t row0 = (size_t)g * 512 + (size_t)b * 128;
         const float* w = W + row0 * 128 + n; bf16_t* o = Ag + row0 * 384 + 256 + n;
 #pragma unroll 8
         for (int m = 0; m < 128; ++m) { const float wr_ = w[(size_t)m * 128], wi_ = w[(size_t)m * 128 + 64];
@@ -441,11 +446,11 @@
 
 __device__ __forceinline__ void phase_krope(const Args& a, int tid_in) {
     unsigned char* ws = a.ws;
-    const bf16_t* qkva = (const bf16_t*)(ws + WS_QKVA); const float* slots2 = (const float*)(ws + WS_SLOT2);
-    bf16_t* Kf = (bf16_t*)(ws + WS_KF); const float* rc = (const float*)(ws + WS_ROPE); const float* rsn = rc + (size_t)T * 16;
+    const int bx_ = opq_s(blockIdx.x), gx = bx_ & 7;
+    const bf16_t* qkva = (const bf16_t*)(ws + voff(gx, L_QKVA, 1536)); const float* slots2 = (const float*)(ws + WS_SLOT2);
+    bf16_t* Kf = (bf16_t*)(ws + voff(gx, L_KF, 3072)); const float* rc = (const float*)(ws + WS_ROPE); const float* rsn = rc + (size_t)T * 16;
     const float* gkr = a.in[I_KROPEN];
-    const int NTH = opq_s(gridDim.x) * 512;
-    for (int gt = opq_s(blockIdx.x) * 512 + opq_v(tid_in); gt < T * 4; gt += NTH) { const int tok = gt >> 2, qd = gt & 3;
+    for (int gt = (bx_ >> 3) * 512 + opq_v(tid_in); gt < (int)GTOK * 4; gt += 32 * 512) { const int tok = gx * (int)GTOK + (gt >> 2), qd = gt & 3;
         const u32x2 w1 = *(const u32x2*)(qkva + (size_t)tok * 768 + 640 + 4 * qd), w2 = *(const u32x2*)(qkva + (size_t)tok * 768 + 656 + 4 * qd);
         const float r = rsqrtf(slots2[(size_t)tok * 32 + 20] * (1.0f / 32) + EPS);
         const float x1[4] = {bflo(w1.x), bfhi(w1.x), bflo(w1.y), bfhi(w1.y)}, x2[4] = {bflo(w2.x), bfhi(w2.x), bflo(w2.y), bfhi(w2.y)}; float o1[4], o2[4];
@@ -554,15 +559,16 @@
     return v;
 }
 __device__ __forceinline__ void phase_attn(const Args& a, LAS unsigned char* lds, int tid_in, int j) {
-    const bf16_t* Q = (const bf16_t*)(a.ws + WS_QRAW); const bf16_t* Kf = (const bf16_t*)(a.ws + WS_KF); const bf16_t* Vt = (const bf16_t*)(a.ws + WS_VT); bf16_t* O = (bf16_t*)(a.ws + WS_O);
+    const int gx_ = opq_s(blockIdx.x) & 7;
+    const bf16_t* Q = (const bf16_t*)(a.ws + voff(gx_, L_QRAW, 3072)); const bf16_t* Kf = (const bf16_t*)(a.ws + voff(gx_, L_KF, 3072)); const bf16_t* Vt = (const bf16_t*)(a.ws + voff(gx_, L_VT, 2048)); bf16_t* O = (bf16_t*)(a.ws + voff(gx_, L_O, 2048));
     float B;
     { const int lane = opq_v(tid_in) & 63;
       const float gqn = wave_max(fabsf(a.in[I_QNOPEN][j * 64 + lane])), gkn = wave_max(fabsf(a.in[I_KNOPEN][lane]));
       const float gqr = wave_max(fabsf(a.in[I_QROPEN][j * 32 + (lane & 31)])), gkr = wave_max(fabsf(a.in[I_KROPEN][lane & 31]));
       B = sqrtf(64.f * gqn * gqn + 32.f * gqr * gqr) * sqrtf(64.f * gkn * gkn + 32.f * gkr * gkr) * QSCALE * 1.02f; }
     const bool fixed = (B <= 40.0f);
-    const int G = opq_s(gridDim.x), bx = opq_s(blockIdx.x); const int vcu = (G % 8 == 0) ? (bx % 8) * (G / 8) + bx / 8 : bx;
-    for (int p = vcu; p < NB * NH * 4; p += G) {
+    const int bx = opq_s(blockIdx.x); const int vcu = (bx & 7) * 32 + (bx >> 3);
+    for (int p = vcu * 8; p < vcu * 8 + 8; ++p) {
         const int bh = p >> 2, s = p & 3;
         if (fixed) { attn_unit<true>(lds, Q, Kf, Vt, O, bh / NH, bh % NH, 7 - s, tid_in, -B); attn_unit<true>(lds, Q, Kf, Vt, O, bh / NH, bh % NH, s, tid_in, -B); }
         else { attn_unit<false>(lds, Q, Kf, Vt, O, bh / NH, bh % NH, 7 - s, tid_in, 0.f); attn_unit<false>(lds, Q, Kf, Vt, O, bh / NH, bh % NH, s, tid_in, 0.f); }
@@ -584,8 +590,11 @@
 #define XB_SPIN(cond, bar) do { unsigned _sp = 0; while (cond) { __builtin_amdgcn_s_sleep(1); \
     if ((++_sp & 255u) == 0u) { if (xb_ld(&(bar)[XB_TMO])) break; if (_sp > XB_SPIN_CAP) { atomicAdd(&(bar)[XB_TMO], 1u); break; } } } } while (0)
 
+#ifndef GB_SKIP_WB
+#define GB_SKIP_WB 1
+#endif
 struct XcdBarrier {
-    unsigned* bar; unsigned x;
+    unsigned* bar; unsigned x; unsigned gsz;
     volatile LAS unsigned* st;
 };
 
@@ -594,8 +603,7 @@
     if (threadIdx.x == 0) (void)xb_add(&bar[XB_XCNT(b.x)], 1u);
     return b;
 }
-__device__ __forceinline__ void xcd_barrier_complete(unsigned* bar, unsigned x, unsigned& nloc, unsigned& nx) {
-    const unsigned G = gridDim.x * gridDim.y * gridDim.z;
+__device__ __forceinline__ void xcd_barrier_complete(unsigned* bar, unsigned x, unsigned& nloc, unsigned& nx, unsigned G) {
     unsigned sum, cnt, mine, sp = 0u;
     for (;;) {
         sum = 0u; cnt = 0u; mine = 0u;
@@ -615,12 +623,13 @@
         unsigned* bar = b.bar; asm volatile("" : "+s"(bar));
         __builtin_amdgcn_s_waitcnt(0);
         unsigned nloc = b.st[0], nx = b.st[1];
-        if (nloc == 0u) { xcd_barrier_complete(bar, b.x, nloc, nx); b.st[0] = nloc; b.st[1] = nx; }
+        if (nloc == 0u) { xcd_barrier_complete(bar, b.x, nloc, nx, b.gsz); b.st[0] = nloc; b.st[1] = nx; }
         const unsigned old = xb_add(&bar[XB_XSUB(b.x)], 1u);
         const unsigned gen = old / nloc;
         if (old + 1u == (gen + 1u) * nloc) {
+            if (GB_SKIP_WB == 0 || nx > 1u) {
             __builtin_amdgcn_fence(__ATOMIC_RELEASE, "agent");
-            asm volatile("s_waitcnt vmcnt(0)" ::: "memory");
+            asm volatile("s_waitcnt vmcnt(0)" ::: "memory"); }
             const unsigned og = xb_add(&bar[XB_TOP], 1u);
             const unsigned tg = og / nx;
             if (og + 1u == (tg + 1u) * nx) xb_add(&bar[XB_TOPGEN], 1u);
@@ -663,9 +672,9 @@
 #define TIDV ((s_wid << 6) | lane_id_opq())
     if (threadIdx.x < 64) ((LAS unsigned*)(lds + 131072))[threadIdx.x] = 0u;
     __syncthreads();
-    XcdBarrier xbar = xcd_barrier_post((unsigned*)(a0.ws + WS_BAR), (volatile LAS unsigned*)(lds + 131072));
+    XcdBarrier xbar = xcd_barrier_post((unsigned*)(a0.ws + WS_BAR + (size_t)(bx & 7) * WS_BAR_GRP), (volatile LAS unsigned*)(lds + 131072)); xbar.gsz = 32u;
 #define GRID_SYNC() xcd_barrier(xbar, TIDV)
-#define PHASE_BEGIN(k) { for (int rep_ = 0; rep_ <= (int)REP(k); ++rep_) { if (rep_) GRID_SYNC(); const Args a = *args_ptr(); unsigned char* ws = a.ws; bf16_t* xb = (bf16_t*)(ws + WS_XB); float* slots = (float*)(ws + WS_SLOT); float* slots2 = (float*)(ws + WS_SLOT2); (void)xb; (void)slots; (void)slots2;
+#define PHASE_BEGIN(k) { for (int rep_ = 0; rep_ <= (int)REP(k); ++rep_) { if (rep_) GRID_SYNC(); const Args a = *args_ptr(); unsigned char* ws = a.ws; const int gx = opq_s(bx) & 7; (void)gx; bf16_t* xb = (bf16_t*)(ws + WS_XB); float* slots = (float*)(ws + WS_SLOT); float* slots2 = (float*)(ws + WS_SLOT2); (void)xb; (void)slots; (void)slots2;
 #define PHASE_END   } GRID_SYNC(); }
 #define PHASE_END_LAST(cond) } if (cond) GRID_SYNC(); }
     using namespace pg8;
@@ -677,39 +686,39 @@
     for (int layer = 0; layer < 4; ++layer) {
         if (layer < 2) {
             PHASE_BEGIN(1) { Gemm g{xb, (const bf16_t*)(ws + WS_WIN) + (size_t)layer * DM * DM, DM, DM, DM, 0, 0}; Sched S; S.init(T, DM, 1, opq_s(G), opq_s(bx));
-                EpiScaleBf16<1, false> E{(bf16_t*)(ws + WS_AG), 0, RowScale{slots, 0, 8, 1.0f / DM}, nullptr}; gemm_phase<EpiScaleBf16<1, false>, true>(lds, g, S, E, TIDV); } PHASE_END
-            PHASE_BEGIN(2) { Gemm g{(const bf16_t*)(ws + WS_AG), (const bf16_t*)(ws + WS_BTP) + (size_t)layer * 64 * 256 * 256, 256, 384, 256, 4096L * 384, 256L * 256}; Sched S; S.init(4096, 256, 64, opq_s(G), opq_s(bx));
-                EpiSsmP E{(float*)(ws + WS_WST)}; gemm_phase<EpiSsmP, true>(lds, g, S, E, TIDV); } PHASE_END
+                EpiScaleBf16<1, false> E{(bf16_t*)(ws + voff(gx, L_AG, 48)), 0, RowScale{slots, 0, 8, 1.0f / DM}, nullptr}; gemm_phase<EpiScaleBf16<1, false>, true>(lds, g, S, E, TIDV); } PHASE_END
+            PHASE_BEGIN(2) { Gemm g{(const bf16_t*)(ws + loff_(gx, L_AG)), (const bf16_t*)(ws + WS_BTP) + (size_t)layer * 64 * 256 * 256, 256, 384, 256, 512L * 384, 256L * 256}; Sched S; S.init_local(1, opq_s(bx));
+                EpiSsmP E{(float*)(ws + loff_(gx, L_WST))}; gemm_phase<EpiSsmP, true>(lds, g, S, E, TIDV); } PHASE_END
             PHASE_BEGIN(3) phase_scan(a, layer, TIDV); PHASE_END
-            PHASE_BEGIN(4) { Gemm g{(const bf16_t*)(ws + WS_AG), (const bf16_t*)(ws + WS_BTY) + (size_t)layer * 64 * 256 * 384, 384, 384, 384, 4096L * 384, 256L * 384}; Sched S; S.init(4096, 256, 64, opq_s(G), opq_s(bx));
-                EpiSsmY E{(const bf16_t*)(ws + WS_AG), a.in[I_SD] + layer * DM, (bf16_t*)(ws + WS_Z)}; gemm_phase<EpiSsmY, true>(lds, g, S, E, TIDV); } PHASE_END
-            PHASE_BEGIN(5) { Gemm g{(const bf16_t*)(ws + WS_Z), (const bf16_t*)(ws + WS_WGLU) + (size_t)layer * 2 * DM * DM, DM, DM, DM, 0, 0}; Sched S; S.init(T, 2 * DM, 1, opq_s(G), opq_s(bx));
+            PHASE_BEGIN(4) { Gemm g{(const bf16_t*)(ws + loff_(gx, L_AG)), (const bf16_t*)(ws + WS_BTY) + (size_t)layer * 64 * 256 * 384, 384, 384, 384, 512L * 384, 256L * 384}; Sched S; S.init_local(1, opq_s(bx));
+                EpiSsmY E{(const bf16_t*)(ws + loff_(gx, L_AG)), a.in[I_SD] + layer * DM, (bf16_t*)(ws + loff_(gx, L_Z))}; gemm_phase<EpiSsmY, true>(lds, g, S, E, TIDV); } PHASE_END
+            PHASE_BEGIN(5) { Gemm g{(const bf16_t*)(ws + voff(gx, L_Z, 2048)), (const bf16_t*)(ws + WS_WGLU) + (size_t)layer * 2 * DM * DM, DM, DM, DM, 0, 0}; Sched S; S.init(T, 2 * DM, 1, opq_s(G), opq_s(bx));
                 EpiRes<true> E{a.out, xb, slots, false}; gemm_phase<EpiRes<true>, true>(lds, g, S, E, TIDV); } PHASE_END
         } else {
             const int j = layer - 2;
             if (j == 0) {
                 PHASE_BEGIN(6) { Gemm g{xb, (const bf16_t*)(ws + WS_WQKVA), DM, DM, DM, 0, 0}; Sched S; S.init(T, 768, 1, opq_s(G), opq_s(bx));
-                    EpiScaleBf16<0, true> E{(bf16_t*)(ws + WS_QKVA), 768, RowScale{slots, 0, 8, 1.0f / DM}, slots2}; gemm_phase<EpiScaleBf16<0, true>, true>(lds, g, S, E, TIDV); } PHASE_END
+                    EpiScaleBf16<0, true> E{(bf16_t*)(ws + voff(gx, L_QKVA, 1536)), 768, RowScale{slots, 0, 8, 1.0f / DM}, slots2}; gemm_phase<EpiScaleBf16<0, true>, true>(lds, g, S, E, TIDV); } PHASE_END
                 PHASE_BEGIN(7) { phase_krope(a, TIDV);
-                    { Gemm g{(const bf16_t*)(ws + WS_QKVA) + 384, (const bf16_t*)(ws + WS_WKVB), 256, 768, 256, 0, 0}; Sched S; S.init(T, 1024, 1, opq_s(G), opq_s(bx));
-                      EpiHead E{(bf16_t*)(ws + WS_KF), RowScale{slots2, 12, 2, 1.0f / 256}, a.in[I_KNOPEN], nullptr, nullptr, nullptr, 1.0f}; gemm_phase<EpiHead, true>(lds, g, S, E, TIDV); }
-                    { Gemm g{(const bf16_t*)(ws + WS_WKVB) + (size_t)1024 * 256, (const bf16_t*)(ws + WS_QKVA) + 384, 256, 256, 768, 0, 0}; Sched S; S.init(1024, T, 1, opq_s(G), opq_s(bx));
-                      EpiVt E{(bf16_t*)(ws + WS_VT), slots2}; gemm_phase<EpiVt, true>(lds, g, S, E, TIDV); }
-                    { Gemm g{(const bf16_t*)(ws + WS_QKVA), (const bf16_t*)(ws + WS_WQB), 384, 768, 384, 0, 0}; Sched S; S.init(T, 1536, 1, opq_s(G), opq_s(bx));
-                      EpiHead E{(bf16_t*)(ws + WS_QRAW), RowScale{slots2, 0, 3, 1.0f / 384}, a.in[I_QNOPEN], a.in[I_QROPEN], (const float*)(ws + WS_ROPE), (const float*)(ws + WS_ROPE) + (size_t)T * 16, QSCALE}; gemm_phase<EpiHead, true>(lds, g, S, E, TIDV); } } PHASE_END
+                    { Gemm g{(const bf16_t*)(ws + voff(gx, L_QKVA, 1536)) + 384, (const bf16_t*)(ws + WS_WKVB), 256, 768, 256, 0, 0}; Sched S; S.init(T, 1024, 1, opq_s(G), opq_s(bx));
+                      EpiHead E{(bf16_t*)(ws + voff(gx, L_KF, 3072)), RowScale{slots2, 12, 2, 1.0f / 256}, a.in[I_KNOPEN], nullptr, nullptr, nullptr, 1.0f}; gemm_phase<EpiHead, true>(lds, g, S, E, TIDV); }
+                    { Gemm g{(const bf16_t*)(ws + WS_WKVB) + (size_t)1024 * 256, (const bf16_t*)(ws + voff(gx, L_QKVA, 1536)) + 384, 256, 256, 768, 0, 0}; Sched S; S.init_local(2, opq_s(bx));
+                      EpiVt E{(bf16_t*)(ws + voff(gx, L_VT, 2048)), slots2}; gemm_phase<EpiVt, true>(lds, g, S, E, TIDV); }
+                    { Gemm g{(const bf16_t*)(ws + voff(gx, L_QKVA, 1536)), (const bf16_t*)(ws + WS_WQB), 384, 768, 384, 0, 0}; Sched S; S.init(T, 1536, 1, opq_s(G), opq_s(bx));
+                      EpiHead E{(bf16_t*)(ws + voff(gx, L_QRAW, 3072)), RowScale{slots2, 0, 3, 1.0f / 384}, a.in[I_QNOPEN], a.in[I_QROPEN], (const float*)(ws + WS_ROPE), (const float*)(ws + WS_ROPE) + (size_t)T * 16, QSCALE}; gemm_phase<EpiHead, true>(lds, g, S, E, TIDV); } } PHASE_END
             } else {
                 PHASE_BEGIN(10) { Gemm g{xb, (const bf16_t*)(ws + WS_WQA3), DM, DM, DM, 0, 0}; Sched S; S.init(T, 512, 1, opq_s(G), opq_s(bx));
-                    EpiScaleBf16<0, true> E{(bf16_t*)(ws + WS_QKVA), 512, RowScale{slots, 0, 8, 1.0f / DM}, slots2}; gemm_phase<EpiScaleBf16<0, true>, true>(lds, g, S, E, TIDV); } PHASE_END
-                PHASE_BEGIN(11) { Gemm g{(const bf16_t*)(ws + WS_QKVA), (const bf16_t*)(ws + WS_WQB) + (size_t)1536 * 384, 384, 512, 384, 0, 0}; Sched S; S.init(T, 1536, 1, opq_s(G), opq_s(bx));
-                    EpiHead E{(bf16_t*)(ws + WS_QRAW), RowScale{slots2, 0, 3, 1.0f / 384}, a.in[I_QNOPEN] + 64, a.in[I_QROPEN] + 32, (const float*)(ws + WS_ROPE), (const float*)(ws + WS_ROPE) + (size_t)T * 16, QSCALE}; gemm_phase<EpiHead, true>(lds, g, S, E, TIDV); } PHASE_END
+                    EpiScaleBf16<0, true> E{(bf16_t*)(ws + voff(gx, L_QKVA, 1024)), 512, RowScale{slots, 0, 8, 1.0f / DM}, slots2}; gemm_phase<EpiScaleBf16<0, true>, true>(lds, g, S, E, TIDV); } PHASE_END
+                PHASE_BEGIN(11) { Gemm g{(const bf16_t*)(ws + voff(gx, L_QKVA, 1024)), (const bf16_t*)(ws + WS_WQB) + (size_t)1536 * 384, 384, 512, 384, 0, 0}; Sched S; S.init(T, 1536, 1, opq_s(G), opq_s(bx));
+                    EpiHead E{(bf16_t*)(ws + voff(gx, L_QRAW, 3072)), RowScale{slots2, 0, 3, 1.0f / 384}, a.in[I_QNOPEN] + 64, a.in[I_QROPEN] + 32, (const float*)(ws + WS_ROPE), (const float*)(ws + WS_ROPE) + (size_t)T * 16, QSCALE}; gemm_phase<EpiHead, true>(lds, g, S, E, TIDV); } PHASE_END
             }
             PHASE_BEGIN(13) phase_attn(a, lds, TIDV, j); PHASE_END
-            PHASE_BEGIN(14) { Gemm g{(const bf16_t*)(ws + WS_O), (const bf16_t*)(ws + WS_WO) + (size_t)j * DM * DM, DM, DM, DM, 0, 0}; Sched S; S.init(T, DM, 1, opq_s(G), opq_s(bx));
+            PHASE_BEGIN(14) { Gemm g{(const bf16_t*)(ws + voff(gx, L_O, 2048)), (const bf16_t*)(ws + WS_WO) + (size_t)j * DM * DM, DM, DM, DM, 0, 0}; Sched S; S.init(T, DM, 1, opq_s(G), opq_s(bx));
                 EpiRes<false> E{a.out, xb, slots, false}; gemm_phase<EpiRes<false>, true>(lds, g, S, E, TIDV); } PHASE_END
         }
         PHASE_BEGIN(15) { Gemm g{xb, (const bf16_t*)(ws + WS_WGU) + (size_t)layer * 2 * FF * DM, DM, DM, DM, 0, 0}; Sched S; S.init(T, 2 * FF, 1, opq_s(G), opq_s(bx));
-            EpiSwiGLU E{(bf16_t*)(ws + WS_FFA), RowScale{slots, 0, 8, 1.0f / DM}}; gemm_phase<EpiSwiGLU, true>(lds, g, S, E, TIDV); } PHASE_END
-        PHASE_BEGIN(16) { Gemm g{(const bf16_t*)(ws + WS_FFA), (const bf16_t*)(ws + WS_WDN) + (size_t)layer * DM * FF, FF, FF, FF, 0, 0}; Sched S; S.init(T, DM, 1, opq_s(G), opq_s(bx));
+            EpiSwiGLU E{(bf16_t*)(ws + voff(gx, L_FFA, 5632)), RowScale{slots, 0, 8, 1.0f / DM}}; gemm_phase<EpiSwiGLU, true>(lds, g, S, E, TIDV); } PHASE_END
+        PHASE_BEGIN(16) { Gemm g{(const bf16_t*)(ws + voff(gx, L_FFA, 5632)), (const bf16_t*)(ws + WS_WDN) + (size_t)layer * DM * FF, FF, FF, FF, 0, 0}; Sched S; S.init(T, DM, 1, opq_s(G), opq_s(bx));
             EpiRes<false> E{a.out, xb, slots, layer == 3}; gemm_phase<EpiRes<false>, true>(lds, g, S, E, TIDV); } PHASE_END_LAST(layer < 3)
     }
 }
@@ -724,6 +733,7 @@
         (void)hipOccupancyMaxActiveBlocksPerMultiprocessor(&per, (const void*)yoco_fwd, 512, LDS_BYTES);
         if (per < 1) per = 1;
         grid = cus * per;
+        if (grid != 256) { fprintf(stderr, "kernel_launch: this build needs a 256-workgroup grid (8 groups of 32), got %d; nothing launched\n", grid); grid = -1; return; }
         fprintf(stderr, "kernel_launch: grid %d (cus %d x %d)\n", grid, cus, per);
     }
     if (grid < 0) return;
```

After: 8.172 ms. About the same (-0.9%).
